# Optimization experiments

Measured on AMD Instinct MI355X. Metric: run time of the kernel, lower is better.

The kernel has to match this reference:

```python
"""Hybrid YOCO-style decoder trunk: gated linear attention (GLA) self-decoder layer(s), then multi-head latent attention (MLA) cross-decoder layer(s) that all read ONE shared compressed K/V built from the residual stream after the last GLA layer.

Every layer: [half-step SwiGLU] -> [token mixer] -> [half-step SwiGLU] (Conformer macaron). Every sub-layer uses sandwich RMSNorm plus adaLN shift/scale/gate from a per-sequence conditioning vector c.
Inputs: x (BATCH, SEQ, D_MODEL) float32, c (BATCH, D_MODEL) float32, positions (BATCH, SEQ) int32, plus parameters.
Output: (BATCH, SEQ, D_MODEL).
"""
import jax, jax.numpy as jnp
from jax import lax

D_MODEL = 1024
BATCH = 8
SEQ = 4096
DEPTH = 2

N_A_LAYERS = DEPTH // 2
N_B_LAYERS = DEPTH - N_A_LAYERS
N_SUBLAYERS = 3
GLA_HEADS = 4
GLA_DK = D_MODEL // 2 // GLA_HEADS
GLA_DV = D_MODEL // GLA_HEADS
GLA_GATE_RANK = 16
GLA_TAU = 16.0
GLA_CHUNK = 64
MLA_HEADS = 8
QK_NOPE = 128
QK_ROPE = 64
V_HEAD = 128
KV_LORA = 256
Q_LORA = 384
ROPE_THETA = 10000.0
Q_BLOCK = 128
D_FF = 2816
EPS = 1e-6
MAX_POS_OFFSET = 1024


def rmsnorm(x, g):
    xf = x.astype(jnp.float32)
    y = xf * lax.rsqrt(jnp.mean(xf * xf, axis=-1, keepdims=True) + EPS)
    return (y * g.astype(jnp.float32)).astype(x.dtype)


def swiglu(h, w_gu, w_down):
    gate, up = jnp.split(h @ w_gu, 2, axis=-1)
    return (jax.nn.silu(gate) * up) @ w_down


def sublayer(x, shift, scale, gate, g_pre, g_post, fn, res_weight):
    h = rmsnorm(x, g_pre) * (1 + scale[:, None, :]) + shift[:, None, :]
    return x + res_weight * gate[:, None, :] * rmsnorm(fn(h), g_post)


def rope_tables(positions):
    inv_freq = ROPE_THETA ** (-jnp.arange(0, QK_ROPE, 2, dtype=jnp.float32) / QK_ROPE)
    ang = positions.astype(jnp.float32)[..., None] * inv_freq
    return jnp.cos(ang), jnp.sin(ang)


def apply_rope(x, cos, sin):
    cos = cos.astype(x.dtype)
    sin = sin.astype(x.dtype)
    x1, x2 = jnp.split(x, 2, axis=-1)
    return jnp.concatenate([x1 * cos - x2 * sin, x1 * sin + x2 * cos], axis=-1)


def gla_chunked(q, k, v, log_a):
    '''Causal gated linear attention, S_t = diag(a_t) S_{t-1} + k_t^T v_t, o_t = q_t S_t.
    q, k, log_a: (B, S, H, DK); v: (B, S, H, DV). Chunkwise: intra-chunk quadratic, inter-chunk state scan.'''
    B, S, H, DK = q.shape
    C = GLA_CHUNK
    N = S // C
    f32 = jnp.float32

    def chunks(t):
        return t.astype(f32).reshape(B, N, C, H, t.shape[-1]).transpose(0, 3, 1, 2, 4)

    q, k, v, log_a = chunks(q) * DK ** -0.5, chunks(k), chunks(v), chunks(log_a)
    b = jnp.cumsum(log_a, axis=3)
    b_last = b[:, :, :, -1:, :]
    q_dec = q * jnp.exp(b)
    k_dec = k * jnp.exp(-b)
    causal = jnp.tril(jnp.ones((C, C), dtype=bool))
    att = jnp.where(causal, jnp.einsum('bhnid,bhnjd->bhnij', q_dec, k_dec), 0.0)
    o_intra = jnp.einsum('bhnij,bhnjv->bhniv', att, v)
    upd = jnp.einsum('bhncd,bhncv->bhndv', k * jnp.exp(b_last - b), v)
    decay = jnp.exp(b_last[:, :, :, 0, :])

    def step(state, inp):
        dec, u = inp
        return dec[..., None] * state + u, state

    s0 = jnp.zeros((B, H, DK, v.shape[-1]), f32)
    _, states = lax.scan(step, s0, (jnp.moveaxis(decay, 2, 0), jnp.moveaxis(upd, 2, 0)))
    states = jnp.moveaxis(states, 0, 2)
    o = o_intra + jnp.einsum('bhncd,bhndv->bhncv', q_dec, states)
    return o.transpose(0, 2, 3, 1, 4).reshape(B, S, H, v.shape[-1])


def gla_mixer(h, w_in, w_gate_up, b_gate, g_out, w_out):
    B, S, _ = h.shape
    kd = GLA_HEADS * GLA_DK
    vd = GLA_HEADS * GLA_DV
    q, k, v, g_low, r = jnp.split(h @ w_in, [kd, 2 * kd, 2 * kd + vd, 2 * kd + vd + GLA_GATE_RANK], axis=-1)
    log_a = jax.nn.log_sigmoid((g_low @ w_gate_up + b_gate).astype(jnp.float32)) / GLA_TAU
    o = gla_chunked(q.reshape(B, S, GLA_HEADS, GLA_DK), k.reshape(B, S, GLA_HEADS, GLA_DK),
                    v.reshape(B, S, GLA_HEADS, GLA_DV), log_a.reshape(B, S, GLA_HEADS, GLA_DK))
    o = rmsnorm(o, g_out).astype(h.dtype).reshape(B, S, vd)
    return (o * jax.nn.silu(r)) @ w_out


def mla_shared_kv(h, w_kv_a, g_kv, w_kv_b, cos, sin):
    '''Shared key/value side of MLA: compressed latent, per-head keys/values, decoupled rotary key.'''
    B, S, _ = h.shape
    c_kv, k_pe = jnp.split(h @ w_kv_a, [KV_LORA], axis=-1)
    c_kv = rmsnorm(c_kv, g_kv)
    k_rope = apply_rope(k_pe, cos, sin)
    kv = (c_kv @ w_kv_b).reshape(B, S, MLA_HEADS, QK_NOPE + V_HEAD)
    k_nope, v = jnp.split(kv, [QK_NOPE], axis=-1)
    return k_nope, k_rope, v


def mla_mixer(h, k_nope, k_rope, v, w_dq, g_q, w_uq, w_out, cos, sin):
    B, S, _ = h.shape
    c_q = rmsnorm(h @ w_dq, g_q)
    q = (c_q @ w_uq).reshape(B, S, MLA_HEADS, QK_NOPE + QK_ROPE)
    q_nope, q_rope = jnp.split(q, [QK_NOPE], axis=-1)
    q_rope = apply_rope(q_rope, cos[:, :, None, :], sin[:, :, None, :])
    scale = (QK_NOPE + QK_ROPE) ** -0.5
    nb = S // Q_BLOCK
    qn_blocks = q_nope.reshape(B, nb, Q_BLOCK, MLA_HEADS, QK_NOPE).transpose(1, 0, 2, 3, 4)
    qr_blocks = q_rope.reshape(B, nb, Q_BLOCK, MLA_HEADS, QK_ROPE).transpose(1, 0, 2, 3, 4)
    key_pos = jnp.arange(S)
    neg = jnp.finfo(jnp.float32).min

    def attend(args):
        qn, qr, blk = args
        s = (jnp.einsum('bqhd,bkhd->bhqk', qn, k_nope) +
             jnp.einsum('bqhr,bkr->bhqk', qr, k_rope)).astype(jnp.float32) * scale
        q_pos = blk * Q_BLOCK + jnp.arange(Q_BLOCK)
        s = jnp.where(key_pos[None, :] <= q_pos[:, None], s, neg)
        p = jax.nn.softmax(s, axis=-1).astype(v.dtype)
        return jnp.einsum('bhqk,bkhv->bqhv', p, v)

    o = lax.map(attend, (qn_blocks, qr_blocks, jnp.arange(nb)))
    o = o.transpose(1, 0, 2, 3, 4).reshape(B, S, MLA_HEADS * V_HEAD)
    return o @ w_out


def setup_inputs(seed: int = 0) -> dict:
    key = jax.random.key(seed)
    ks = jax.random.split(key, 24)
    D = D_MODEL
    f32 = jnp.float32

    def w(k, shape, fan_in):
        return jax.random.normal(k, shape, f32) * fan_in ** -0.5

    def gain(k, shape):
        return 1.0 + 0.1 * jax.random.normal(k, shape, f32)

    def bias(k, shape):
        return 0.01 * jax.random.normal(k, shape, f32)

    gla_in_cols = 2 * GLA_HEADS * GLA_DK + 2 * GLA_HEADS * GLA_DV + GLA_GATE_RANK
    offsets = jax.random.randint(ks[2], (BATCH, 1), 0, MAX_POS_OFFSET, dtype=jnp.int32)
    return {
        'x': jax.random.normal(ks[0], (BATCH, SEQ, D), f32),
        'c': jax.random.normal(ks[1], (BATCH, D), f32),
        'positions': offsets + jnp.arange(SEQ, dtype=jnp.int32)[None, :],
        'cond_w': w(ks[3], (DEPTH, D, 3 * N_SUBLAYERS * D), D),
        'cond_b': bias(ks[4], (DEPTH, 3 * N_SUBLAYERS * D)),
        'norm_g': gain(ks[5], (DEPTH, N_SUBLAYERS, 2, D)),
        'ffn_w_gu': w(ks[6], (DEPTH, 2, D, 2 * D_FF), D),
        'ffn_w_down': w(ks[7], (DEPTH, 2, D_FF, D), D_FF),
        'gla_w_in': w(ks[8], (N_A_LAYERS, D, gla_in_cols), D),
        'gla_w_gate_up': w(ks[9], (N_A_LAYERS, GLA_GATE_RANK, GLA_HEADS * GLA_DK), GLA_GATE_RANK),
        'gla_b_gate': 0.1 * jax.random.normal(ks[10], (N_A_LAYERS, GLA_HEADS * GLA_DK), f32),
        'gla_g_out': gain(ks[11], (N_A_LAYERS, GLA_DV)),
        'gla_w_out': w(ks[12], (N_A_LAYERS, GLA_HEADS * GLA_DV, D), GLA_HEADS * GLA_DV),
        'kv_g_in': gain(ks[13], (D,)),
        'kv_cond_w': w(ks[14], (D, 2 * D), D),
        'kv_cond_b': bias(ks[15], (2 * D,)),
        'mla_w_kv_a': w(ks[16], (D, KV_LORA + QK_ROPE), D),
        'mla_g_kv': gain(ks[17], (KV_LORA,)),
        'mla_w_kv_b': w(ks[18], (KV_LORA, MLA_HEADS * (QK_NOPE + V_HEAD)), KV_LORA),
        'mla_w_dq': w(ks[19], (N_B_LAYERS, D, Q_LORA), D),
        'mla_g_q': gain(ks[20], (N_B_LAYERS, Q_LORA)),
        'mla_w_uq': w(ks[21], (N_B_LAYERS, Q_LORA, MLA_HEADS * (QK_NOPE + QK_ROPE)), Q_LORA),
        'mla_w_out': w(ks[22], (N_B_LAYERS, MLA_HEADS * V_HEAD, D), MLA_HEADS * V_HEAD),
    }


def reference(x, c, positions, cond_w, cond_b, norm_g, ffn_w_gu, ffn_w_down,
              gla_w_in, gla_w_gate_up, gla_b_gate, gla_g_out, gla_w_out,
              kv_g_in, kv_cond_w, kv_cond_b, mla_w_kv_a, mla_g_kv, mla_w_kv_b,
              mla_w_dq, mla_g_q, mla_w_uq, mla_w_out):
    cos, sin = rope_tables(positions)
    c_act = jax.nn.silu(c)
    k_nope = k_rope = v_shared = None
    for layer in range(DEPTH):
        mods = jnp.split(c_act @ cond_w[layer] + cond_b[layer], 3 * N_SUBLAYERS, axis=-1)
        g = norm_g[layer]
        x = sublayer(x, mods[0], mods[1], mods[2], g[0, 0], g[0, 1],
                     lambda h: swiglu(h, ffn_w_gu[layer, 0], ffn_w_down[layer, 0]), 0.5)
        if layer < N_A_LAYERS:
            i = layer
            x = sublayer(x, mods[3], mods[4], mods[5], g[1, 0], g[1, 1],
                         lambda h: gla_mixer(h, gla_w_in[i], gla_w_gate_up[i], gla_b_gate[i],
                                             gla_g_out[i], gla_w_out[i]), 1.0)
        else:
            i = layer - N_A_LAYERS
            x = sublayer(x, mods[3], mods[4], mods[5], g[1, 0], g[1, 1],
                         lambda h: mla_mixer(h, k_nope, k_rope, v_shared, mla_w_dq[i], mla_g_q[i],
                                             mla_w_uq[i], mla_w_out[i], cos, sin), 1.0)
        x = sublayer(x, mods[6], mods[7], mods[8], g[2, 0], g[2, 1],
                     lambda h: swiglu(h, ffn_w_gu[layer, 1], ffn_w_down[layer, 1]), 0.5)
        if layer == N_A_LAYERS - 1:
            kv_shift, kv_scale = jnp.split(c_act @ kv_cond_w + kv_cond_b, 2, axis=-1)
            h_kv = rmsnorm(x, kv_g_in) * (1 + kv_scale[:, None, :]) + kv_shift[:, None, :]
            k_nope, k_rope, v_shared = mla_shared_kv(h_kv, mla_w_kv_a, mla_g_kv, mla_w_kv_b, cos, sin)
    return x
```

## Files before the change

### kernel.hip

```cpp
#include <hip/hip_runtime.h>
#include <hip/hip_cooperative_groups.h>
#include <cstdio>
namespace cg = cooperative_groups;

#define LAS __attribute__((address_space(3)))
#define DI __device__ __forceinline__
typedef unsigned short bf16_t;
typedef short bf16x8 __attribute__((ext_vector_type(8)));
typedef float f32x2 __attribute__((ext_vector_type(2)));
typedef float f32x4 __attribute__((ext_vector_type(4)));
typedef float f32x16 __attribute__((ext_vector_type(16)));
typedef unsigned u32x2 __attribute__((ext_vector_type(2)));
typedef unsigned u32x4 __attribute__((ext_vector_type(4)));
typedef __bf16 bf16v2 __attribute__((ext_vector_type(2)));

#ifndef MULTI_LAUNCH
#define MULTI_LAUNCH 0
#endif
#ifndef DUP_MASK
#define DUP_MASK 0u
#endif

constexpr int T = 32768, D = 1024, SEQ = 4096, NB = 8, DFF = 2816;
constexpr int NTHREADS = 512;
constexpr int LDS_BYTES = 131072 + 16;
constexpr float EPS = 1e-6f;
enum { PH_PRO = 0, PH_ROW0, PH_A_G1, PH_A_G2, PH_ROW1, PH_GIN, PH_GLA_CHUNK, PH_GLA_SCAN, PH_GLA_GATE, PH_GOUT, PH_ROW2, PH_B_G1, PH_B_G2, PH_ROW3,
       PH_KVA, PH_C_G1, PH_C_G2, PH_ROW4, PH_DQ_KVB, PH_CQ, PH_UQ, PH_ATTN, PH_MOUT, PH_ROW5, PH_D_G1, PH_D_G2, PH_ROW6, NPH };

constexpr size_t SZ_WGU = (size_t)5632 * 1024 * 2, SZ_WDN = (size_t)1024 * 2816 * 2, SZ_WGIN = (size_t)3328 * 1024 * 2;
constexpr size_t OFF_BAR = 0;
constexpr size_t OFF_WGU = 16384;
constexpr size_t OFF_WDN = OFF_WGU + SZ_WGU;
constexpr size_t OFF_WGIN = OFF_WDN + SZ_WDN;
constexpr size_t OFF_WGOUT = OFF_WGIN + SZ_WGIN;
constexpr size_t OFF_WKVA = OFF_WGOUT + (size_t)1024 * 1024 * 2;
constexpr size_t OFF_WKVB = OFF_WKVA + (size_t)512 * 1024 * 2;
constexpr size_t OFF_WDQ = OFF_WKVB + (size_t)2048 * 256 * 2;
constexpr size_t OFF_WUQ = OFF_WDQ + (size_t)512 * 1024 * 2;
constexpr size_t OFF_WMOUT = OFF_WUQ + (size_t)1536 * 384 * 2;
constexpr size_t OFF_MODS = OFF_WMOUT + (size_t)1024 * 1024 * 2;
constexpr size_t OFF_KVMODS = OFF_MODS + (size_t)2 * 8 * 9216 * 4;
constexpr size_t OFF_COS = OFF_KVMODS + (size_t)8 * 2048 * 4;
constexpr size_t OFF_SIN = OFF_COS + (size_t)T * 32 * 4;
constexpr size_t OFF_GLOW = OFF_SIN + (size_t)T * 32 * 4;
constexpr size_t OFF_CKVN = OFF_GLOW + (size_t)T * 16 * 4;
constexpr size_t OFF_KROPE = OFF_CKVN + (size_t)T * 256 * 2;
constexpr size_t OFF_H = OFF_KROPE + (size_t)T * 64 * 2;
constexpr size_t OFF_Y = OFF_H + (size_t)T * 1024 * 2;
constexpr size_t OFF_BIG = OFF_Y + (size_t)T * 1024 * 4;
constexpr size_t SZ_BIG = (size_t)T * 2048 * 2 + (size_t)T * 1536 * 2;
constexpr size_t OFF_VTA = OFF_BIG + (size_t)T * 3328 * 2;
constexpr size_t OFF_DEC = OFF_VTA + (size_t)1536 * 32768;
constexpr size_t WS_END = (OFF_DEC + (size_t)2048 * 512 > OFF_BIG + SZ_BIG) ? OFF_DEC + (size_t)2048 * 512 : OFF_BIG + SZ_BIG;
static_assert(WS_END <= (size_t)536870912, "workspace");
static_assert(SZ_BIG >= (size_t)T * 3328 * 2 && SZ_BIG >= (size_t)T * 2816 * 2, "big");

struct Prm {
    const float* x; const float* c; const int* pos; const float* cond_w; const float* cond_b; const float* norm_g;
    const float* ffn_gu; const float* ffn_dn; const float* gla_w_in; const float* gla_w_gate_up; const float* gla_b_gate;
    const float* gla_g_out; const float* gla_w_out; const float* kv_g_in; const float* kv_cond_w; const float* kv_cond_b;
    const float* w_kv_a; const float* g_kv; const float* w_kv_b; const float* w_dq; const float* g_q; const float* w_uq; const float* w_mout;
    float* out; unsigned char* ws; int ph_lo, ph_hi;
};

DI float bf2f(unsigned short b) { return __uint_as_float(((unsigned)b) << 16); }
DI unsigned pk2(float lo, float hi) { f32x2 v = {lo, hi}; bf16v2 b = __builtin_convertvector(v, bf16v2); return __builtin_bit_cast(unsigned, b); }
DI bf16_t f2bf(float f) { return (bf16_t)(pk2(f, 0.f) & 0xffffu); }
DI float lo_f(unsigned u) { return __uint_as_float(u << 16); }
DI float hi_f(unsigned u) { return __uint_as_float(u & 0xffff0000u); }
DI float wave_sum(float v) {
#pragma unroll
    for (int o = 32; o > 0; o >>= 1) v += __shfl_xor(v, o);
    return v;
}
DI float silu_f(float v) { return v / (1.f + __expf(-v)); }
DI int crow(int reg, int hf) { return (reg & 3) + 8 * (reg >> 2) + 4 * hf; }
DI int lthread() { int t = threadIdx.x; asm volatile("" : "+v"(t)); return t; }
DI int lblock() { int t = blockIdx.x; asm volatile("" : "+s"(t)); return t; }
#define MFMA32(a, b, c) __builtin_amdgcn_mfma_f32_32x32x16_bf16((a), (b), (c), 0, 0, 0)

namespace pg8 {
constexpr int BM = 256, BK = 64, HALF = 128, HTB = HALF * BK * 2, STAGE_BYTES = 8 * HTB, NXCD = 8, WGM = 8;
DI int lds_byte(int r, int c) { const int st = (r >> 4) * 2 + (c >> 5), rr = r & 15, cc = c & 31, ob = rr * 64 + cc * 2; return st * 1024 + (ob ^ (((ob >> 9) & 1) << 5)); }
DI void stage_rc(int b, int& R, int& C) { const int st = b / 1024, sb = b % 1024, swz = sb ^ (((sb >> 9) & 1) << 5); R = (st >> 1) * 16 + swz / 64; C = (st & 1) * 32 + (swz % 64) / 2; }
DI int perm32(int rho) { const int n = rho >> 4, i = rho & 15; return 8 * (i >> 2) + 4 * n + (i & 3); }

struct Unit { int pm, pn; };
struct Gemm { const bf16_t* A; const bf16_t* Bt; int M, N, K; };

struct StaticOrder {
    int nM, nN, nwg, G, c;
    DI void init(int M, int N, int G_, int c_) { nM = M / BM; nN = N / BM; nwg = nM * nN; G = G_; c = c_; }
    DI bool next(int i, Unit& u) const {
        const long L = (long)i * G + c; if (L >= nwg) return false;
        int wgid = (int)L; { const int q = nwg / NXCD, r = nwg % NXCD, xcd = wgid % NXCD, off = wgid / NXCD; wgid = (xcd < r ? xcd * (q + 1) : r * (q + 1) + (xcd - r) * q) + off; }
        const int nig = WGM * nN, gid = wgid / nig, fm = gid * WGM, gsz = (nM - fm) < WGM ? (nM - fm) : WGM;
        u.pm = fm + ((wgid % nig) % gsz); u.pn = (wgid % nig) / gsz; return true;
    }
};

struct EpiF32 {
    static constexpr bool PERM = false;
    float* C; int ldc;
    DI void operator()(const f32x4 (&acc)[2][2][4][2], const Unit& u, int wr, int wc, int fr, int fq) const {
        const int row0 = u.pm * BM + wr * 64 + fr, col0 = u.pn * BM + wc * 32 + 4 * fq;
#pragma unroll
        for (int ai = 0; ai < 2; ++ai)
#pragma unroll
            for (int m = 0; m < 4; ++m) { float* rowp = C + (size_t)(row0 + ai * HALF + m * 16) * ldc + col0;
#pragma unroll
                for (int bj = 0; bj < 2; ++bj)
#pragma unroll
                    for (int n = 0; n < 2; ++n) *(f32x4*)(rowp + bj * HALF + n * 16) = acc[ai][bj][m][n]; }
    }
};
struct EpiBf16 {
    static constexpr bool PERM = true;
    bf16_t* O; int ldc; float* glow; int glow_pn;
    DI void operator()(const f32x4 (&acc)[2][2][4][2], const Unit& u, int wr, int wc, int fr, int fq) const {
        const int row0 = u.pm * BM + wr * 64 + fr, col0 = u.pn * BM + wc * 32 + 8 * fq;
        const bool gl = (glow != nullptr) && (u.pn == glow_pn) && (wc == 0) && (fq < 2);
#pragma unroll
        for (int ai = 0; ai < 2; ++ai)
#pragma unroll
            for (int m = 0; m < 4; ++m) { const int row = row0 + ai * HALF + m * 16; bf16_t* rowp = O + (size_t)row * ldc + col0;
#pragma unroll
                for (int bj = 0; bj < 2; ++bj) { const f32x4 v0 = acc[ai][bj][m][0], v1 = acc[ai][bj][m][1];
                    u32x4 pk; pk[0] = pk2(v0[0], v0[1]); pk[1] = pk2(v0[2], v0[3]); pk[2] = pk2(v1[0], v1[1]); pk[3] = pk2(v1[2], v1[3]);
                    *(u32x4*)(rowp + bj * HALF) = pk;
                    if (bj == 0 && gl) { *(f32x4*)(glow + (size_t)row * 16 + 8 * fq) = v0; *(f32x4*)(glow + (size_t)row * 16 + 8 * fq + 4) = v1; } } }
    }
};
struct EpiSwiglu {
    static constexpr bool PERM = true;
    bf16_t* O;
    DI void operator()(const f32x4 (&acc)[2][2][4][2], const Unit& u, int wr, int wc, int fr, int fq) const {
        const int row0 = u.pm * BM + wr * 64 + fr, col0 = u.pn * HALF + wc * 32 + 8 * fq;
#pragma unroll
        for (int ai = 0; ai < 2; ++ai)
#pragma unroll
            for (int m = 0; m < 4; ++m) { bf16_t* rowp = O + (size_t)(row0 + ai * HALF + m * 16) * DFF + col0;
                const f32x4 g0 = acc[ai][0][m][0], g1 = acc[ai][0][m][1], u0 = acc[ai][1][m][0], u1 = acc[ai][1][m][1];
                u32x4 pk;
                pk[0] = pk2(silu_f(g0[0]) * u0[0], silu_f(g0[1]) * u0[1]); pk[1] = pk2(silu_f(g0[2]) * u0[2], silu_f(g0[3]) * u0[3]);
                pk[2] = pk2(silu_f(g1[0]) * u1[0], silu_f(g1[1]) * u1[1]); pk[3] = pk2(silu_f(g1[2]) * u1[2], silu_f(g1[3]) * u1[3]);
                *(u32x4*)rowp = pk; }
    }
};

template <class Epi>
DI void gemm_phase(LAS unsigned char* lds, const Gemm g, const StaticOrder& S, const Epi& E) {
    const int tid = lthread(), wid = __builtin_amdgcn_readfirstlane(tid >> 6), lane = tid & 63, wr = wid >> 2, wc = wid & 3, fr = lane & 15, fq = lane >> 4;
    const int K = g.K, nt = K / BK;
    unsigned voffA[2], voffB[2];
#pragma unroll
    for (int i = 0; i < 2; ++i) { int R, C; stage_rc(tid * 16 + i * 8192, R, C); const int Rb = Epi::PERM ? ((R & ~31) + perm32(R & 31)) : R;
        voffA[i] = (unsigned)(R * K + C) * 2u; voffB[i] = (unsigned)(Rb * K + C) * 2u; }
    const size_t kstep = (size_t)(BK * 2);
    const size_t hstep = (size_t)HALF * K * 2;
    const size_t tstep = 2 * hstep;
    const unsigned ldsw = (unsigned)wid * 1024u;
    const int aoff = lds_byte(wr * 64 + fr, fq * 8), boff = lds_byte(wc * 32 + fr, fq * 8);
#define PG8_SA(b, h) (((b) * 2 + (h)) * HTB)
#define PG8_SB(b, h) ((4 + (b) * 2 + (h)) * HTB)
#define PG8_STAGE(bufoff, gbase, voff) do { _Pragma("unroll") for (int _i = 0; _i < 2; ++_i) \
        __builtin_amdgcn_global_load_lds((const unsigned*)((const char*)(gbase) + (voff)[_i]), (LAS unsigned*)(lds + (bufoff) + ldsw + _i * 8192), 16, 0, 0); } while (0)
#define PG8_LDA(dst, b, h) do { _Pragma("unroll") for (int m = 0; m < 4; ++m) _Pragma("unroll") for (int k = 0; k < 2; ++k) dst[m][k] = *(const LAS bf16x8*)(lds + PG8_SA(b, h) + aoff + m * 2048 + k * 1024); } while (0)
#define PG8_LDB(dst, b, h) do { _Pragma("unroll") for (int n = 0; n < 2; ++n) _Pragma("unroll") for (int k = 0; k < 2; ++k) dst[n][k] = *(const LAS bf16x8*)(lds + PG8_SB(b, h) + boff + n * 2048 + k * 1024); } while (0)
#define PG8_MMA(ai, bj, At, Bt) do { __builtin_amdgcn_s_setprio(1); _Pragma("unroll") for (int m = 0; m < 4; ++m) _Pragma("unroll") for (int n = 0; n < 2; ++n) _Pragma("unroll") for (int k = 0; k < 2; ++k) \
        acc[ai][bj][m][n] = __builtin_amdgcn_mfma_f32_16x16x32_bf16(Bt[n][k], At[m][k], acc[ai][bj][m][n], 0, 0, 0); __builtin_amdgcn_s_setprio(0); } while (0)
#define PG8_WAIT_V(n) asm volatile("s_waitcnt vmcnt(" #n ")" ::: "memory")
#define PG8_WAIT_L(n) asm volatile("s_waitcnt lgkmcnt(" #n ")" ::: "memory")
#define PG8_BAR __builtin_amdgcn_s_barrier()
#define PG8_SCHED __builtin_amdgcn_sched_barrier(0)
    Unit cur, nxt; int ui = 0;
    if (!S.next(0, cur)) return;
    f32x4 acc[2][2][4][2];
#pragma unroll
    for (int a = 0; a < 2; ++a)
#pragma unroll
        for (int b = 0; b < 2; ++b)
#pragma unroll
            for (int m = 0; m < 4; ++m)
#pragma unroll
                for (int n = 0; n < 2; ++n) acc[a][b][m][n] = (f32x4){0.f, 0.f, 0.f, 0.f};
    bf16x8 At[4][2], B0[2][2], B1[2][2];
    const char* cA = (const char*)g.A + (size_t)cur.pm * tstep; const char* cB = (const char*)g.Bt + (size_t)cur.pn * tstep;
    PG8_STAGE(PG8_SB(0, 0), cB, voffB); PG8_STAGE(PG8_SA(0, 0), cA, voffA); PG8_STAGE(PG8_SB(0, 1), cB + hstep, voffB); PG8_STAGE(PG8_SA(0, 1), cA + hstep, voffA);
    if (wr == 1) PG8_BAR;
    PG8_WAIT_V(4); PG8_BAR;
    PG8_STAGE(PG8_SB(1, 0), cB + kstep, voffB); PG8_STAGE(PG8_SA(1, 0), cA + kstep, voffA); PG8_STAGE(PG8_SB(1, 1), cB + hstep + kstep, voffB);
    PG8_WAIT_V(6); PG8_BAR;
    for (;;) {
        const bool has_next = S.next(ui + 1, nxt);
        const char* nA = has_next ? (const char*)g.A + (size_t)nxt.pm * tstep : cA; const char* nB = has_next ? (const char*)g.Bt + (size_t)nxt.pn * tstep : cB;
        for (int t = 0; t < nt; t += 2) {
            const bool last = (t == nt - 2);
            const char* a1 = cA + (size_t)(t + 1) * kstep;
            const char* a2 = last ? nA : cA + (size_t)(t + 2) * kstep; const char* b2 = last ? nB : cB + (size_t)(t + 2) * kstep;
            const char* a3 = a2 + kstep; const char* b3 = b2 + kstep;
            PG8_LDB(B0, 0, 0); PG8_SCHED; PG8_LDA(At, 0, 0); PG8_STAGE(PG8_SA(1, 1), a1 + hstep, voffA);
            PG8_WAIT_L(8); PG8_BAR; PG8_WAIT_L(0); PG8_MMA(0, 0, At, B0); PG8_BAR; PG8_SCHED;
            PG8_LDB(B1, 0, 1); PG8_STAGE(PG8_SB(0, 0), b2, voffB);
            PG8_BAR; PG8_WAIT_L(0); PG8_MMA(0, 1, At, B1); PG8_BAR;
            PG8_LDA(At, 0, 1); PG8_STAGE(PG8_SA(0, 0), a2, voffA);
            PG8_BAR; PG8_WAIT_L(0); PG8_MMA(1, 0, At, B0); PG8_BAR; PG8_SCHED;
            PG8_STAGE(PG8_SB(0, 1), b2 + hstep, voffB);
            PG8_WAIT_V(6); PG8_BAR; PG8_MMA(1, 1, At, B1); PG8_BAR;
            PG8_LDB(B0, 1, 0); PG8_SCHED; PG8_LDA(At, 1, 0); PG8_STAGE(PG8_SA(0, 1), a2 + hstep, voffA);
            PG8_WAIT_L(8); PG8_BAR; PG8_WAIT_L(0); PG8_MMA(0, 0, At, B0); PG8_BAR; PG8_SCHED;
            PG8_LDB(B1, 1, 1); PG8_STAGE(PG8_SB(1, 0), b3, voffB);
            PG8_BAR; PG8_WAIT_L(0); PG8_MMA(0, 1, At, B1); PG8_BAR;
            PG8_LDA(At, 1, 1); PG8_STAGE(PG8_SA(1, 0), a3, voffA);
            PG8_BAR; PG8_WAIT_L(0); PG8_MMA(1, 0, At, B0); PG8_BAR; PG8_SCHED;
            PG8_STAGE(PG8_SB(1, 1), b3 + hstep, voffB);
            PG8_WAIT_V(6); PG8_BAR; PG8_MMA(1, 1, At, B1); PG8_BAR;
        }
        E(acc, cur, wr, wc, fr, fq);
        if (!has_next) break;
#pragma unroll
        for (int a = 0; a < 2; ++a)
#pragma unroll
            for (int b = 0; b < 2; ++b)
#pragma unroll
                for (int m = 0; m < 4; ++m)
#pragma unroll
                    for (int n = 0; n < 2; ++n) acc[a][b][m][n] = (f32x4){0.f, 0.f, 0.f, 0.f};
        cur = nxt; cA = nA; cB = nB; ++ui;
    }
    PG8_WAIT_V(0);
    if (wr == 0) PG8_BAR;
    PG8_BAR;
#undef PG8_SA
#undef PG8_SB
#undef PG8_STAGE
#undef PG8_LDA
#undef PG8_LDB
#undef PG8_MMA
#undef PG8_WAIT_V
#undef PG8_WAIT_L
#undef PG8_BAR
#undef PG8_SCHED
}
}

enum { WM_ID = 0, WM_GU, WM_GIN, WM_LIM320, WM_LIM384 };
DI int wmap(int mode, int r) {
    switch (mode) {
        case WM_GU: { const int t = r >> 8, w = r & 255; return w < 128 ? t * 128 + w : DFF + t * 128 + (w - 128); }
        case WM_GIN: return r < 2048 ? r : (r < 3072 ? r + 16 : (r < 3088 ? r - 1024 : -1));
        case WM_LIM320: return r < 320 ? r : -1;
        case WM_LIM384: return r < 384 ? r : -1;
        default: return r;
    }
}
DI void convert_w(LAS unsigned char* lds, const float* __restrict__ src, int K, int N, bf16_t* __restrict__ dst, int Nd, int mode) {
    LAS float* tile = (LAS float*)lds;
    const int tid = lthread(), ntk = K >> 6, ntiles = (Nd >> 6) * ntk;
    const int lk = tid >> 3, lj = (tid & 7) * 8;
    const int sj = tid >> 3, sk = (tid & 7) * 8;
    for (int t = lblock(); t < ntiles; t += gridDim.x) {
        const int r0 = (t / ntk) << 6, k0 = (t % ntk) << 6;
        const int n0 = wmap(mode, r0 + lj), n7 = wmap(mode, r0 + lj + 7);
        const float* sp = src + (size_t)(k0 + lk) * N;
        if (n0 >= 0 && n7 == n0 + 7 && ((N & 3) == 0) && ((n0 & 3) == 0)) {
            const f32x4 a = *(const f32x4*)(sp + n0), b = *(const f32x4*)(sp + n0 + 4);
            tile[lk * 65 + lj] = a[0]; tile[lk * 65 + lj + 1] = a[1]; tile[lk * 65 + lj + 2] = a[2]; tile[lk * 65 + lj + 3] = a[3];
            tile[lk * 65 + lj + 4] = b[0]; tile[lk * 65 + lj + 5] = b[1]; tile[lk * 65 + lj + 6] = b[2]; tile[lk * 65 + lj + 7] = b[3];
        } else {
#pragma unroll
            for (int j = 0; j < 8; ++j) { const int n = wmap(mode, r0 + lj + j); tile[lk * 65 + lj + j] = (n >= 0) ? sp[n] : 0.f; }
        }
        __syncthreads();
        { u32x4 pk;
#pragma unroll
          for (int j2 = 0; j2 < 4; ++j2) pk[j2] = pk2(tile[(sk + 2 * j2) * 65 + sj], tile[(sk + 2 * j2 + 1) * 65 + sj]);
          *(u32x4*)(dst + (size_t)(r0 + sj) * K + k0 + sk) = pk; }
        __syncthreads();
    }
}
DI void convert_ffn(LAS unsigned char* lds, const Prm& p, int l, int f) {
    const int idx = l * 2 + f;
    convert_w(lds, p.ffn_gu + (size_t)idx * 1024 * 5632, 1024, 5632, (bf16_t*)(p.ws + OFF_WGU), 5632, WM_GU);
    convert_w(lds, p.ffn_dn + (size_t)idx * 2816 * 1024, 2816, 1024, (bf16_t*)(p.ws + OFF_WDN), 1024, WM_ID);
}

DI void mods_phase(LAS unsigned char* lds, const Prm& p) {
    LAS float* cact = (LAS float*)lds;
    LAS float* red = (LAS float*)(lds + 32768);
    const int tid = lthread();
    for (int i = tid; i < 8192; i += NTHREADS) cact[i] = silu_f(p.c[i]);
    __syncthreads();
    float* mods = (float*)(p.ws + OFF_MODS); float* kvm = (float*)(p.ws + OFF_KVMODS);
    for (int item = lblock(); item < 320; item += gridDim.x) {
        const int col0 = item * 64;
        const float* W; int N, cc; const float* bias; float* out; int obs;
        if (col0 < 18432) { const int l = col0 / 9216; cc = col0 - l * 9216; W = p.cond_w + (size_t)l * 1024 * 9216; N = 9216; bias = p.cond_b + l * 9216; out = mods + (size_t)l * 8 * 9216; obs = 9216; }
        else { cc = col0 - 18432; W = p.kv_cond_w; N = 2048; bias = p.kv_cond_b; out = kvm; obs = 2048; }
        const int j = tid & 63, kg = tid >> 6;
        float a0 = 0.f, a1 = 0.f, a2 = 0.f, a3 = 0.f, a4 = 0.f, a5 = 0.f, a6 = 0.f, a7 = 0.f;
        const float* wp = W + (size_t)(kg * 128) * N + cc + j;
#pragma unroll 4
        for (int k = 0; k < 128; ++k) { const float w = wp[(size_t)k * N]; const int kk = kg * 128 + k;
            a0 += cact[kk] * w; a1 += cact[1024 + kk] * w; a2 += cact[2048 + kk] * w; a3 += cact[3072 + kk] * w;
            a4 += cact[4096 + kk] * w; a5 += cact[5120 + kk] * w; a6 += cact[6144 + kk] * w; a7 += cact[7168 + kk] * w; }
        red[(kg * 8 + 0) * 64 + j] = a0; red[(kg * 8 + 1) * 64 + j] = a1; red[(kg * 8 + 2) * 64 + j] = a2; red[(kg * 8 + 3) * 64 + j] = a3;
        red[(kg * 8 + 4) * 64 + j] = a4; red[(kg * 8 + 5) * 64 + j] = a5; red[(kg * 8 + 6) * 64 + j] = a6; red[(kg * 8 + 7) * 64 + j] = a7;
        __syncthreads();
        { const int b = tid >> 6; float s = bias[cc + j];
#pragma unroll
          for (int q = 0; q < 8; ++q) s += red[(q * 8 + b) * 64 + j];
          out[(size_t)b * obs + cc + j] = s; }
        __syncthreads();
    }
}
DI void rope_tables(const Prm& p) {
    float* COS = (float*)(p.ws + OFF_COS); float* SIN = (float*)(p.ws + OFF_SIN);
    const int gt = lblock() * NTHREADS + lthread(), nth = gridDim.x * NTHREADS;
    for (int idx = gt; idx < T * 32; idx += nth) {
        const int t = idx >> 5, i = idx & 31;
        const float inv = powf(10000.f, -(float)(2 * i) / 64.f);
        const float ang = (float)p.pos[t] * inv;
        COS[idx] = cosf(ang); SIN[idx] = sinf(ang);
    }
}

struct RowP {
    const float* xin; const bf16_t* y; float* xout; float rw; const float* gate; int gate_bs; const float* g_post;
    const float* g1; const float* sh1; const float* sc1; int bs1; bf16_t* h1;
    const float* g2; const float* sh2; const float* sc2; int bs2; bf16_t* h2;
};
DI void rowwise_phase(const RowP& a) {
    const int tidx_ = lthread(); const int lane = tidx_ & 63, gw = lblock() * 8 + (tidx_ >> 6), nw = gridDim.x * 8;
    for (int row = gw; row < T; row += nw) {
        const int b = row >> 12;
        f32x4 xv[4];
#pragma unroll
        for (int i = 0; i < 4; ++i) xv[i] = *(const f32x4*)(a.xin + (size_t)row * D + i * 256 + lane * 4);
        if (a.y) {
            f32x4 yv[4]; float ss = 0.f;
#pragma unroll
            for (int i = 0; i < 4; ++i) { const u32x2 yr = *(const u32x2*)(a.y + (size_t)row * D + i * 256 + lane * 4);
                yv[i][0] = lo_f(yr[0]); yv[i][1] = hi_f(yr[0]); yv[i][2] = lo_f(yr[1]); yv[i][3] = hi_f(yr[1]);
                ss += yv[i][0] * yv[i][0] + yv[i][1] * yv[i][1] + yv[i][2] * yv[i][2] + yv[i][3] * yv[i][3]; }
            ss = wave_sum(ss);
            const float rstd = rsqrtf(ss * (1.f / D) + EPS) * a.rw;
#pragma unroll
            for (int i = 0; i < 4; ++i) { const int col = i * 256 + lane * 4;
                const f32x4 gt = *(const f32x4*)(a.gate + (size_t)b * a.gate_bs + col), gp = *(const f32x4*)(a.g_post + col);
                xv[i] = xv[i] + gt * (yv[i] * rstd) * gp;
                *(f32x4*)(a.xout + (size_t)row * D + col) = xv[i]; }
        }
        if (a.h1) {
            float ss = 0.f;
#pragma unroll
            for (int i = 0; i < 4; ++i) ss += xv[i][0] * xv[i][0] + xv[i][1] * xv[i][1] + xv[i][2] * xv[i][2] + xv[i][3] * xv[i][3];
            ss = wave_sum(ss);
            const float rstd = rsqrtf(ss * (1.f / D) + EPS);
#pragma unroll
            for (int i = 0; i < 4; ++i) { const int col = i * 256 + lane * 4;
                const f32x4 g = *(const f32x4*)(a.g1 + col), sc = *(const f32x4*)(a.sc1 + (size_t)b * a.bs1 + col), sh = *(const f32x4*)(a.sh1 + (size_t)b * a.bs1 + col);
                const f32x4 hv = (xv[i] * rstd) * g * (sc + 1.f) + sh;
                u32x2 pk; pk[0] = pk2(hv[0], hv[1]); pk[1] = pk2(hv[2], hv[3]);
                *(u32x2*)(a.h1 + (size_t)row * D + col) = pk; }
            if (a.h2) {
#pragma unroll
                for (int i = 0; i < 4; ++i) { const int col = i * 256 + lane * 4;
                    const f32x4 g = *(const f32x4*)(a.g2 + col), sc = *(const f32x4*)(a.sc2 + (size_t)b * a.bs2 + col), sh = *(const f32x4*)(a.sh2 + (size_t)b * a.bs2 + col);
                    const f32x4 hv = (xv[i] * rstd) * g * (sc + 1.f) + sh;
                    u32x2 pk; pk[0] = pk2(hv[0], hv[1]); pk[1] = pk2(hv[2], hv[3]);
                    *(u32x2*)(a.h2 + (size_t)row * D + col) = pk; }
            }
        }
    }
}

DI void ckv_phase(const Prm& p) {
    const float* raw = (const float*)(p.ws + OFF_Y); bf16_t* ckvn = (bf16_t*)(p.ws + OFF_CKVN); bf16_t* krope = (bf16_t*)(p.ws + OFF_KROPE);
    const float* COS = (const float*)(p.ws + OFF_COS); const float* SIN = (const float*)(p.ws + OFF_SIN);
    const int tidx_ = lthread(); const int lane = tidx_ & 63, gw = lblock() * 8 + (tidx_ >> 6), nw = gridDim.x * 8;
    for (int row = gw; row < T; row += nw) {
        const f32x4 v = *(const f32x4*)(raw + (size_t)row * 512 + lane * 4);
        float ss = wave_sum(v[0] * v[0] + v[1] * v[1] + v[2] * v[2] + v[3] * v[3]);
        const float rstd = rsqrtf(ss * (1.f / 256.f) + EPS);
        const f32x4 g = *(const f32x4*)(p.g_kv + lane * 4);
        u32x2 pk; pk[0] = pk2(v[0] * rstd * g[0], v[1] * rstd * g[1]); pk[1] = pk2(v[2] * rstd * g[2], v[3] * rstd * g[3]);
        *(u32x2*)(ckvn + (size_t)row * 256 + lane * 4) = pk;
        if (lane < 32) {
            const float x1 = raw[(size_t)row * 512 + 256 + lane], x2 = raw[(size_t)row * 512 + 288 + lane];
            const float c = COS[(size_t)row * 32 + lane], s = SIN[(size_t)row * 32 + lane];
            krope[(size_t)row * 64 + lane] = f2bf(x1 * c - x2 * s);
            krope[(size_t)row * 64 + 32 + lane] = f2bf(x1 * s + x2 * c);
        }
    }
}
DI void cq_phase(const Prm& p) {
    const float* raw = (const float*)(p.ws + OFF_Y); bf16_t* cqn = (bf16_t*)(p.ws + OFF_Y + (size_t)T * 512 * 4);
    const int tidx_ = lthread(); const int lane = tidx_ & 63, gw = lblock() * 8 + (tidx_ >> 6), nw = gridDim.x * 8;
    for (int row = gw; row < T; row += nw) {
        f32x2 v[3]; float ss = 0.f;
#pragma unroll
        for (int i = 0; i < 3; ++i) { v[i] = *(const f32x2*)(raw + (size_t)row * 512 + i * 128 + lane * 2); ss += v[i][0] * v[i][0] + v[i][1] * v[i][1]; }
        ss = wave_sum(ss);
        const float rstd = rsqrtf(ss * (1.f / 384.f) + EPS);
#pragma unroll
        for (int i = 0; i < 3; ++i) { const f32x2 g = *(const f32x2*)(p.g_q + i * 128 + lane * 2);
            *(unsigned*)(cqn + (size_t)row * 384 + i * 128 + lane * 2) = pk2(v[i][0] * rstd * g[0], v[i][1] * rstd * g[1]); }
    }
}
DI void gla_gate_phase(const Prm& p) {
    const float* og = (const float*)(p.ws + OFF_Y); const bf16_t* proj = (const bf16_t*)(p.ws + OFF_BIG); bf16_t* hout = (bf16_t*)(p.ws + OFF_H);
    const float* oint = (const float*)(p.ws + OFF_BIG);
    const int tidx_ = lthread(); const int lane = tidx_ & 63, gw = lblock() * 8 + (tidx_ >> 6), nw = gridDim.x * 8;
    for (int row = gw; row < T; row += nw) {
        f32x4 v[4]; float ss = 0.f;
#pragma unroll
        for (int i = 0; i < 4; ++i) { v[i] = *(const f32x4*)(og + (size_t)row * D + lane * 16 + i * 4) + *(const f32x4*)(oint + (size_t)row * 1664 + lane * 16 + i * 4);
            ss += v[i][0] * v[i][0] + v[i][1] * v[i][1] + v[i][2] * v[i][2] + v[i][3] * v[i][3]; }
#pragma unroll
        for (int o = 8; o > 0; o >>= 1) ss += __shfl_xor(ss, o);
        const float rstd = rsqrtf(ss * (1.f / 256.f) + EPS);
        const u32x4 r0 = *(const u32x4*)(proj + (size_t)row * 3328 + 2048 + lane * 16), r1 = *(const u32x4*)(proj + (size_t)row * 3328 + 2048 + lane * 16 + 8);
        const int gc = (lane & 15) * 16;
        u32x4 o0, o1;
#pragma unroll
        for (int i = 0; i < 4; ++i) {
            const f32x4 g = *(const f32x4*)(p.gla_g_out + gc + i * 4);
            const unsigned ra = (i < 2) ? r0[2 * i] : r1[2 * (i - 2)], rb = (i < 2) ? r0[2 * i + 1] : r1[2 * (i - 2) + 1];
            const float e0 = v[i][0] * rstd * g[0] * silu_f(lo_f(ra)), e1 = v[i][1] * rstd * g[1] * silu_f(hi_f(ra));
            const float e2 = v[i][2] * rstd * g[2] * silu_f(lo_f(rb)), e3 = v[i][3] * rstd * g[3] * silu_f(hi_f(rb));
            if (i < 2) { o0[2 * i] = pk2(e0, e1); o0[2 * i + 1] = pk2(e2, e3); } else { o1[2 * (i - 2)] = pk2(e0, e1); o1[2 * (i - 2) + 1] = pk2(e2, e3); }
        }
        *(u32x4*)(hout + (size_t)row * D + lane * 16) = o0; *(u32x4*)(hout + (size_t)row * D + lane * 16 + 8) = o1;
    }
}

DI bf16_t* gla_vt_ptr(unsigned char* ws, int ci) { return (bf16_t*)(ci < 1536 ? ws + OFF_VTA + (size_t)ci * 32768 : ws + OFF_CKVN + (size_t)(ci - 1536) * 32768); }
DI void gla_chunk_phase(LAS unsigned char* lds, const Prm& p) {
    const int tid = lthread(), wid = __builtin_amdgcn_readfirstlane(tid >> 6), lane = tid & 63, r = lane & 31, hf = lane >> 5;
    LAS float* GL = (LAS float*)(lds);
    LAS float* LA = (LAS float*)(lds + 4096);
    LAS unsigned char* ATT = lds + 4096;
    LAS float* SEG = (LAS float*)(lds + 36864);
    LAS float* BL = (LAS float*)(lds + 38912);
    LAS unsigned char* QD = lds + 39424;
    LAS unsigned char* KD = lds + 56832;
    LAS unsigned char* KUT = lds + 74240;
    LAS unsigned char* VTs = lds + 92672;
    const bf16_t* proj = (const bf16_t*)(p.ws + OFF_BIG); const float* glow = (const float*)(p.ws + OFF_GLOW); float* og = (float*)(p.ws + OFF_Y);
    bf16_t* QDg = (bf16_t*)(p.ws + OFF_H); bf16_t* KUTg = (bf16_t*)(p.ws + OFF_H + (size_t)2048 * 16384); float* DECg = (float*)(p.ws + OFF_DEC);
    const float qscale = 0.08838834764831845f;
    const int seg = tid >> 7, c = tid & 127;
    const int kp = tid >> 4, kc8 = tid & 15;
    const int vpp = tid >> 5, vc8 = tid & 31;
    const int grow = tid >> 2, gc4 = tid & 3;
    for (int ci = lblock(); ci < 2048; ci += gridDim.x) {
        const int b = ci >> 8, h = (ci >> 6) & 3, n = ci & 63;
        const size_t t0 = (size_t)b * SEQ + (size_t)n * 64;
        float wg[16];
#pragma unroll
        for (int q = 0; q < 16; ++q) wg[q] = p.gla_w_gate_up[q * 512 + h * 128 + c];
        const float bg = p.gla_b_gate[h * 128 + c];
        u32x4 qraw[2], kraw[2], vraw[4]; f32x4 glraw = {0.f, 0.f, 0.f, 0.f};
#pragma unroll
        for (int i = 0; i < 2; ++i) { const bf16_t* rp = proj + (t0 + 2 * kp + i) * 3328 + h * 128 + kc8 * 8; qraw[i] = *(const u32x4*)rp; kraw[i] = *(const u32x4*)(rp + 512); }
#pragma unroll
        for (int i = 0; i < 4; ++i) vraw[i] = *(const u32x4*)(proj + (t0 + 2 * vpp + (i & 1) + 32 * (i >> 1)) * 3328 + 1024 + h * 256 + vc8 * 8);
        if (tid < 256) glraw = *(const f32x4*)(glow + (t0 + grow) * 16 + gc4 * 4);
        if (tid < 256) *(LAS f32x4*)(GL + grow * 16 + gc4 * 4) = glraw;
        __syncthreads();
        float bs[16]; float run = 0.f;
#pragma unroll
        for (int i = 0; i < 16; ++i) { const int row = seg * 16 + i; float z = bg;
            const f32x4 g0 = *(const LAS f32x4*)(GL + row * 16), g1 = *(const LAS f32x4*)(GL + row * 16 + 4), g2 = *(const LAS f32x4*)(GL + row * 16 + 8), g3 = *(const LAS f32x4*)(GL + row * 16 + 12);
            z += g0[0] * wg[0] + g0[1] * wg[1] + g0[2] * wg[2] + g0[3] * wg[3] + g1[0] * wg[4] + g1[1] * wg[5] + g1[2] * wg[6] + g1[3] * wg[7]
               + g2[0] * wg[8] + g2[1] * wg[9] + g2[2] * wg[10] + g2[3] * wg[11] + g3[0] * wg[12] + g3[1] * wg[13] + g3[2] * wg[14] + g3[3] * wg[15];
            const float ls = fminf(z, 0.f) - __logf(1.f + __expf(-fabsf(z)));
            run += ls * 0.0625f; bs[i] = run; }
        SEG[seg * 128 + c] = run;
        __syncthreads();
        { float off = 0.f;
#pragma unroll
          for (int s = 0; s < 3; ++s) off += (s < seg) ? SEG[s * 128 + c] : 0.f;
#pragma unroll
          for (int i = 0; i < 16; ++i) LA[(seg * 16 + i) * 128 + c] = bs[i] + off;
          if (seg == 3) BL[c] = bs[15] + off; }
        __syncthreads();
        {
            const f32x4 l0 = *(const LAS f32x4*)(BL + kc8 * 8), l1 = *(const LAS f32x4*)(BL + kc8 * 8 + 4);
            f32x4 ba0 = *(const LAS f32x4*)(LA + (2 * kp) * 128 + kc8 * 8), ba1 = *(const LAS f32x4*)(LA + (2 * kp) * 128 + kc8 * 8 + 4);
            f32x4 bb0 = *(const LAS f32x4*)(LA + (2 * kp + 1) * 128 + kc8 * 8), bb1 = *(const LAS f32x4*)(LA + (2 * kp + 1) * 128 + kc8 * 8 + 4);
            u32x4 qd0, kd0, qd1, kd1;
            const int kcol = (kp ^ ((kc8 & 7) << 2)) * 4;
#pragma unroll
            for (int j2 = 0; j2 < 4; ++j2) {
                const float bl_a = (j2 < 2) ? l0[2 * j2] : l1[2 * (j2 - 2)], bl_b = (j2 < 2) ? l0[2 * j2 + 1] : l1[2 * (j2 - 2) + 1];
                const float a_a = (j2 < 2) ? ba0[2 * j2] : ba1[2 * (j2 - 2)], a_b = (j2 < 2) ? ba0[2 * j2 + 1] : ba1[2 * (j2 - 2) + 1];
                const float b_a = (j2 < 2) ? bb0[2 * j2] : bb1[2 * (j2 - 2)], b_b = (j2 < 2) ? bb0[2 * j2 + 1] : bb1[2 * (j2 - 2) + 1];
                const float q0a = lo_f(qraw[0][j2]), q0b = hi_f(qraw[0][j2]), k0a = lo_f(kraw[0][j2]), k0b = hi_f(kraw[0][j2]);
                const float q1a = lo_f(qraw[1][j2]), q1b = hi_f(qraw[1][j2]), k1a = lo_f(kraw[1][j2]), k1b = hi_f(kraw[1][j2]);
                qd0[j2] = pk2(q0a * qscale * __expf(a_a), q0b * qscale * __expf(a_b)); kd0[j2] = pk2(k0a * __expf(-a_a), k0b * __expf(-a_b));
                qd1[j2] = pk2(q1a * qscale * __expf(b_a), q1b * qscale * __expf(b_b)); kd1[j2] = pk2(k1a * __expf(-b_a), k1b * __expf(-b_b));
                *(LAS unsigned*)(KUT + (kc8 * 8 + 2 * j2) * 144 + kcol) = pk2(k0a * __expf(bl_a - a_a), k1a * __expf(bl_a - b_a));
                *(LAS unsigned*)(KUT + (kc8 * 8 + 2 * j2 + 1) * 144 + kcol) = pk2(k0b * __expf(bl_b - a_b), k1b * __expf(bl_b - b_b));
            }
            *(LAS u32x4*)(QD + ((2 * kp) * 136 + kc8 * 8) * 2) = qd0; *(LAS u32x4*)(KD + ((2 * kp) * 136 + kc8 * 8) * 2) = kd0;
            *(LAS u32x4*)(QD + ((2 * kp + 1) * 136 + kc8 * 8) * 2) = qd1; *(LAS u32x4*)(KD + ((2 * kp + 1) * 136 + kc8 * 8) * 2) = kd1;
        }
        {
            const int vcol0 = (vpp ^ ((vc8 & 7) << 2)) * 4, vcol1 = ((vpp + 16) ^ ((vc8 & 7) << 2)) * 4;
#pragma unroll
            for (int j2 = 0; j2 < 4; ++j2) {
                *(LAS unsigned*)(VTs + (vc8 * 8 + 2 * j2) * 144 + vcol0) = (vraw[0][j2] & 0xffffu) | (vraw[1][j2] << 16);
                *(LAS unsigned*)(VTs + (vc8 * 8 + 2 * j2 + 1) * 144 + vcol0) = (vraw[0][j2] >> 16) | (vraw[1][j2] & 0xffff0000u);
                *(LAS unsigned*)(VTs + (vc8 * 8 + 2 * j2) * 144 + vcol1) = (vraw[2][j2] & 0xffffu) | (vraw[3][j2] << 16);
                *(LAS unsigned*)(VTs + (vc8 * 8 + 2 * j2 + 1) * 144 + vcol1) = (vraw[2][j2] >> 16) | (vraw[3][j2] & 0xffff0000u); }
        }
        __syncthreads();
        if (wid < 4) {
            const int ti = wid >> 1, tj = wid & 1;
            f32x16 acc;
#pragma unroll
            for (int q = 0; q < 16; ++q) acc[q] = 0.f;
            if (tj <= ti) {
#pragma unroll
                for (int ks = 0; ks < 8; ++ks) {
                    const bf16x8 a = *(const LAS bf16x8*)(QD + ((32 * ti + r) * 136 + ks * 16 + 8 * hf) * 2);
                    const bf16x8 bb = *(const LAS bf16x8*)(KD + ((32 * tj + r) * 136 + ks * 16 + 8 * hf) * 2);
                    acc = MFMA32(a, bb, acc); }
            }
#pragma unroll
            for (int q = 0; q < 16; ++q) { const int i = 32 * ti + crow(q, hf), j = 32 * tj + r;
                const float v = (j <= i) ? acc[q] : 0.f;
                *(LAS bf16_t*)(ATT + (i * 72 + j) * 2) = f2bf(v); }
        }
        {
#pragma unroll
            for (int i = 0; i < 2; ++i) { const int e = tid + 512 * i, row = e >> 4, c8 = e & 15;
                *(u32x4*)(QDg + (size_t)ci * 8192 + row * 128 + c8 * 8) = *(const LAS u32x4*)(QD + (row * 136 + c8 * 8) * 2); }
#pragma unroll
            for (int i = 0; i < 2; ++i) { const int e = tid + 512 * i, row = e >> 3, c8 = e & 7;
                *(u32x4*)(KUTg + (size_t)ci * 8192 + row * 64 + c8 * 8) = *(const LAS u32x4*)(KUT + row * 144 + 16 * (c8 ^ ((row >> 3) & 7))); }
            bf16_t* vtg = gla_vt_ptr(p.ws, ci);
#pragma unroll
            for (int i = 0; i < 4; ++i) { const int e = tid + 512 * i, row = e >> 3, c8 = e & 7;
                *(u32x4*)(vtg + row * 64 + c8 * 8) = *(const LAS u32x4*)(VTs + row * 144 + 16 * (c8 ^ ((row >> 3) & 7))); }
            if (tid < 32) { const f32x4 bl = *(const LAS f32x4*)(BL + tid * 4); f32x4 d; d[0] = __expf(bl[0]); d[1] = __expf(bl[1]); d[2] = __expf(bl[2]); d[3] = __expf(bl[3]);
                *(f32x4*)(DECg + (size_t)ci * 128 + tid * 4) = d; }
        }
        __syncthreads();
        {
            f32x16 acc0, acc1;
#pragma unroll
            for (int q = 0; q < 16; ++q) { acc0[q] = 0.f; acc1[q] = 0.f; }
            const int dv = 32 * wid + r, sw = (dv >> 3) & 7;
#pragma unroll
            for (int ks = 0; ks < 4; ++ks) {
                const bf16x8 a0 = *(const LAS bf16x8*)(ATT + (r * 72 + ks * 16 + 8 * hf) * 2);
                const bf16x8 a1 = *(const LAS bf16x8*)(ATT + ((32 + r) * 72 + ks * 16 + 8 * hf) * 2);
                const bf16x8 bb = *(const LAS bf16x8*)(VTs + dv * 144 + 16 * ((2 * ks + hf) ^ sw));
                acc0 = MFMA32(a0, bb, acc0); acc1 = MFMA32(a1, bb, acc1); }
#pragma unroll
            for (int q = 0; q < 16; ++q) { og[(t0 + crow(q, hf)) * D + h * 256 + dv] = acc0[q]; og[(t0 + 32 + crow(q, hf)) * D + h * 256 + dv] = acc1[q]; }
        }
        __syncthreads();
    }
}

DI void gla_scan_phase(LAS unsigned char* lds, const Prm& p) {
    const int tid = lthread(), wid = __builtin_amdgcn_readfirstlane(tid >> 6), lane = tid & 63, r = lane & 31, hf = lane >> 5;
    constexpr int BUF = 36352;
    float* oint = (float*)(p.ws + OFF_BIG);
    const bf16_t* QDg = (const bf16_t*)(p.ws + OFF_H); const bf16_t* KUTg = (const bf16_t*)(p.ws + OFF_H + (size_t)2048 * 16384); const float* DECg = (const float*)(p.ws + OFF_DEC);
    for (int item = lblock(); item < 256; item += gridDim.x) {
        const int bh = item >> 3, sl = item & 7;
        const int b = bh >> 2, h = bh & 3;
        const int ci0 = bh * 64;
        const int dv = 32 * sl + r;
        f32x16 S[4];
#pragma unroll
        for (int t = 0; t < 4; ++t)
#pragma unroll
            for (int q = 0; q < 16; ++q) S[t][q] = 0.f;
        u32x4 sq[2], sk[2]; f32x4 sd = {0.f, 0.f, 0.f, 0.f}; bf16x8 vf[4], vfn[4];
        const int qrow = tid >> 4, qc8 = tid & 15;
        const int krow = tid >> 3, kc8 = tid & 7;
#define SCAN_LOAD(ci_) do { const bf16_t* qg_ = QDg + (size_t)(ci_) * 8192; const bf16_t* kg_ = KUTg + (size_t)(ci_) * 8192; \
        sq[0] = *(const u32x4*)(qg_ + qrow * 128 + qc8 * 8); sq[1] = *(const u32x4*)(qg_ + (qrow + 32) * 128 + qc8 * 8); \
        sk[0] = *(const u32x4*)(kg_ + krow * 64 + kc8 * 8); sk[1] = *(const u32x4*)(kg_ + (krow + 64) * 64 + kc8 * 8); \
        if (tid < 32) sd = *(const f32x4*)(DECg + (size_t)(ci_) * 128 + tid * 4); } while (0)
#define SCAN_STORE(buf_) do { LAS unsigned char* b_ = lds + (buf_) * BUF; \
        *(LAS u32x4*)(b_ + (qrow * 136 + qc8 * 8) * 2) = sq[0]; *(LAS u32x4*)(b_ + ((qrow + 32) * 136 + qc8 * 8) * 2) = sq[1]; \
        *(LAS u32x4*)(b_ + 17408 + (krow * 72 + kc8 * 8) * 2) = sk[0]; *(LAS u32x4*)(b_ + 17408 + ((krow + 64) * 72 + kc8 * 8) * 2) = sk[1]; \
        if (tid < 32) *(LAS f32x4*)(b_ + 35840 + tid * 16) = sd; } while (0)
#define SCAN_VLOAD(dst, ci_) do { const bf16_t* vg_ = gla_vt_ptr(p.ws, (ci_)) + dv * 64 + 8 * hf; \
        _Pragma("unroll") for (int ks = 0; ks < 4; ++ks) dst[ks] = *(const bf16x8*)(vg_ + ks * 16); } while (0)
        SCAN_LOAD(ci0); if (wid == 0) SCAN_VLOAD(vf, ci0); SCAN_STORE(0);
        __syncthreads();
        for (int n = 0; n < 64; ++n) {
            const int cur = n & 1;
            const bool more = (n + 1 < 64);
            if (more) { SCAN_LOAD(ci0 + n + 1); if (wid == 0) SCAN_VLOAD(vfn, ci0 + n + 1); }
            if (wid == 0) {
            const LAS unsigned char* qb = lds + cur * BUF; const LAS unsigned char* kb = qb + 17408; const LAS float* db = (const LAS float*)(qb + 35840);
            const size_t t0 = (size_t)b * SEQ + (size_t)n * 64;
            float* op = oint + t0 * 1664 + h * 256 + dv;
            f32x16 a0, a1;
#pragma unroll
            for (int q = 0; q < 16; ++q) { a0[q] = 0.f; a1[q] = 0.f; }
#pragma unroll
            for (int t = 0; t < 4; ++t)
#pragma unroll
                for (int s = 0; s < 2; ++s) {
                    u32x4 sp;
#pragma unroll
                    for (int j2 = 0; j2 < 4; ++j2) sp[j2] = pk2(S[t][8 * s + 2 * j2], S[t][8 * s + 2 * j2 + 1]);
                    const int dk0 = 32 * t + 16 * s + 4 * hf;
                    const u32x2 l0 = *(const LAS u32x2*)(qb + (r * 136 + dk0) * 2), h0 = *(const LAS u32x2*)(qb + (r * 136 + dk0 + 8) * 2);
                    const u32x2 l1 = *(const LAS u32x2*)(qb + ((32 + r) * 136 + dk0) * 2), h1 = *(const LAS u32x2*)(qb + ((32 + r) * 136 + dk0 + 8) * 2);
                    u32x4 f0, f1; f0[0] = l0[0]; f0[1] = l0[1]; f0[2] = h0[0]; f0[3] = h0[1]; f1[0] = l1[0]; f1[1] = l1[1]; f1[2] = h1[0]; f1[3] = h1[1];
                    a0 = MFMA32(__builtin_bit_cast(bf16x8, f0), __builtin_bit_cast(bf16x8, sp), a0);
                    a1 = MFMA32(__builtin_bit_cast(bf16x8, f1), __builtin_bit_cast(bf16x8, sp), a1); }
#pragma unroll
            for (int q = 0; q < 16; ++q) { op[(size_t)crow(q, hf) * 1664] = a0[q]; op[(size_t)(32 + crow(q, hf)) * 1664] = a1[q]; }
#pragma unroll
            for (int t = 0; t < 4; ++t) {
#pragma unroll
                for (int g = 0; g < 4; ++g) { const f32x4 d4 = *(const LAS f32x4*)(db + 32 * t + 8 * g + 4 * hf);
                    S[t][4 * g] *= d4[0]; S[t][4 * g + 1] *= d4[1]; S[t][4 * g + 2] *= d4[2]; S[t][4 * g + 3] *= d4[3]; }
#pragma unroll
                for (int ks = 0; ks < 4; ++ks) {
                    const bf16x8 a = *(const LAS bf16x8*)(kb + ((32 * t + r) * 72 + ks * 16 + 8 * hf) * 2);
                    S[t] = MFMA32(a, vf[ks], S[t]); }
            }
            }
            if (more) { SCAN_STORE(cur ^ 1);
#pragma unroll
                for (int ks = 0; ks < 4; ++ks) vf[ks] = vfn[ks]; }
            __syncthreads();
        }
#undef SCAN_LOAD
#undef SCAN_STORE
#undef SCAN_VLOAD
    }
}

DI void attn_phase(LAS unsigned char* lds, const Prm& p) {
    const int tid = lthread(), wid = __builtin_amdgcn_readfirstlane(tid >> 6), lane = tid & 63, r = lane & 31, hf = lane >> 5;
    constexpr int KT_STRIDE = 400, KT_BYTES = 64 * KT_STRIDE, VT_STRIDE = 144, VT_BYTES = 128 * VT_STRIDE;
    LAS unsigned char* KT = lds;
    LAS unsigned char* VT = lds + 2 * KT_BYTES;
    const bf16_t* Q = (const bf16_t*)(p.ws + OFF_BIG + (size_t)T * 2048 * 2); const bf16_t* KV = (const bf16_t*)(p.ws + OFF_BIG);
    const bf16_t* KR = (const bf16_t*)(p.ws + OFF_KROPE); bf16_t* AO = (bf16_t*)(p.ws + OFF_H);
    const float* COS = (const float*)(p.ws + OFF_COS); const float* SIN = (const float*)(p.ws + OFF_SIN);
    const float SC = 0.07216878364870322f * 1.4426950408889634f;
    for (int it = lblock(); it < 1024; it += gridDim.x) {
        const int pass = it >> 8, blk = it & 255, bh = blk & 63, g = blk >> 6;
        const int qt = (pass == 0) ? g : (pass == 1) ? 7 - g : (pass == 2) ? 8 + g : 15 - g;
        const int b = bh >> 3, h = bh & 7, q0 = qt * 256;
        const size_t tok0 = (size_t)b * SEQ;
        const int qpos = q0 + 32 * wid + r;
        const size_t qrow = tok0 + qpos;
        bf16x8 qf[12];
        { const bf16_t* qp = Q + qrow * 1536 + h * 192 + 8 * hf;
#pragma unroll
          for (int ks = 0; ks < 12; ++ks) qf[ks] = *(const bf16x8*)(qp + ks * 16);
#pragma unroll
          for (int pr = 0; pr < 2; ++pr) {
              const int i0 = 16 * pr + 8 * hf;
              const f32x4 c0 = *(const f32x4*)(COS + qrow * 32 + i0), c1 = *(const f32x4*)(COS + qrow * 32 + i0 + 4);
              const f32x4 s0 = *(const f32x4*)(SIN + qrow * 32 + i0), s1 = *(const f32x4*)(SIN + qrow * 32 + i0 + 4);
              bf16x8 x1v = qf[8 + pr], x2v = qf[10 + pr], o1, o2;
#pragma unroll
              for (int j = 0; j < 8; ++j) { const float cc = (j < 4) ? c0[j & 3] : c1[j & 3], ss = (j < 4) ? s0[j & 3] : s1[j & 3];
                  const float x1 = bf2f((unsigned short)x1v[j]), x2 = bf2f((unsigned short)x2v[j]);
                  o1[j] = (short)f2bf(x1 * cc - x2 * ss); o2[j] = (short)f2bf(x1 * ss + x2 * cc); }
              qf[8 + pr] = o1; qf[10 + pr] = o2; } }
        float m = -1e30f, l = 0.f;
        f32x16 O[4];
#pragma unroll
        for (int d = 0; d < 4; ++d)
#pragma unroll
            for (int q = 0; q < 16; ++q) O[d][q] = 0.f;
        const int nkt = 4 * (qt + 1);
        u32x4 kraw[3], vraw[2];
        const int kkey = tid >> 4, kc8 = tid & 15;
        const int rkey = tid >> 3, rc8 = tid & 7;
        const int vp = tid >> 4, vc8 = tid & 15;
        const int vrd0 = r * VT_STRIDE + 8 * ((hf) ^ (r >> 3)), vrd1 = r * VT_STRIDE + 8 * ((2 + hf) ^ (r >> 3));
const unsigned offk0 = (unsigned)(kkey * 2048 + kc8 * 8), offk1 = offk0 + 32u * 2048u, offr = (unsigned)(rkey * 64 + rc8 * 8);
        const unsigned offv0 = (unsigned)(2 * vp * 2048 + 128 + vc8 * 8), offv1 = offv0 + 2048u;
        const bf16_t* kvb0 = KV + tok0 * 2048 + h * 256; const bf16_t* krb0 = KR + tok0 * 64;
#define ATT_LOAD(kt_) do { const bf16_t* kvb_ = kvb0 + (size_t)(kt_) * 64 * 2048; const bf16_t* krb_ = krb0 + (size_t)(kt_) * 64 * 64; \
        kraw[0] = *(const u32x4*)(kvb_ + offk0); kraw[1] = *(const u32x4*)(kvb_ + offk1); \
        kraw[2] = *(const u32x4*)(krb_ + offr); \
        vraw[0] = *(const u32x4*)(kvb_ + offv0); vraw[1] = *(const u32x4*)(kvb_ + offv1); } while (0)
#define ATT_STORE(buf_) do { LAS unsigned char* kt_ = KT + (buf_) * KT_BYTES; LAS unsigned char* vt_ = VT + (buf_) * VT_BYTES; \
        *(LAS u32x4*)(kt_ + kkey * KT_STRIDE + kc8 * 16) = kraw[0]; *(LAS u32x4*)(kt_ + (kkey + 32) * KT_STRIDE + kc8 * 16) = kraw[1]; \
        *(LAS u32x4*)(kt_ + rkey * KT_STRIDE + 256 + rc8 * 16) = kraw[2]; \
        _Pragma("unroll") for (int j2 = 0; j2 < 4; ++j2) { \
            const unsigned lo_ = (vraw[0][j2] & 0xffffu) | (vraw[1][j2] << 16), hi_ = (vraw[0][j2] >> 16) | (vraw[1][j2] & 0xffff0000u); \
            *(LAS unsigned*)(vt_ + (vc8 * 8 + 2 * j2) * VT_STRIDE + 4 * (vp ^ (2 * vc8))) = lo_; \
            *(LAS unsigned*)(vt_ + (vc8 * 8 + 2 * j2 + 1) * VT_STRIDE + 4 * (vp ^ (2 * vc8))) = hi_; } } while (0)
        ATT_LOAD(0); ATT_STORE(0);
        __syncthreads();
        for (int kt = 0; kt < nkt; ++kt) {
            const int cur = kt & 1;
            const bool more = (kt + 1 < nkt);
            if (more) ATT_LOAD(kt + 1);
            const int kbase = kt * 64;
            if (kbase <= q0 + 32 * wid + 31) {
                const LAS unsigned char* ktb = KT + cur * KT_BYTES; const LAS unsigned char* vtb = VT + cur * VT_BYTES;
                f32x16 s0, s1;
#pragma unroll
                for (int q = 0; q < 16; ++q) { s0[q] = 0.f; s1[q] = 0.f; }
#pragma unroll
                for (int ks = 0; ks < 12; ++ks) {
                    const bf16x8 a0 = *(const LAS bf16x8*)(ktb + r * KT_STRIDE + ks * 32 + 16 * hf);
                    const bf16x8 a1 = *(const LAS bf16x8*)(ktb + (32 + r) * KT_STRIDE + ks * 32 + 16 * hf);
                    s0 = MFMA32(a0, qf[ks], s0); s1 = MFMA32(a1, qf[ks], s1);
                    }
                const bool diag = (kbase + 63 > q0 + 32 * wid);
                float mx = -1e30f;
#pragma unroll
                for (int q = 0; q < 16; ++q) {
                    float v0 = s0[q], v1 = s1[q];
                    if (diag) { const int key = kbase + crow(q, hf); if (key > qpos) v0 = -1e30f; if (key + 32 > qpos) v1 = -1e30f; }
                    s0[q] = v0; s1[q] = v1; mx = fmaxf(mx, fmaxf(v0, v1)); }
                mx = fmaxf(mx, __shfl_xor(mx, 32)) * SC;
                const float mn = fmaxf(m, mx), alpha = __builtin_amdgcn_exp2f(m - mn);
                const bool changed = __builtin_amdgcn_ballot_w64(mn > m) != 0ull;
                m = mn;
                float ls = 0.f;
#pragma unroll
                for (int q = 0; q < 16; ++q) { s0[q] = __builtin_amdgcn_exp2f(__builtin_fmaf(s0[q], SC, -mn)); s1[q] = __builtin_amdgcn_exp2f(__builtin_fmaf(s1[q], SC, -mn)); ls += s0[q] + s1[q]; }
                l = l * alpha + ls;
                if (changed) {
#pragma unroll
                    for (int d = 0; d < 4; ++d)
#pragma unroll
                        for (int q = 0; q < 16; ++q) O[d][q] *= alpha;
                }
                bf16x8 pb[2][2];
#pragma unroll
                for (int s = 0; s < 2; ++s) {
                    u32x4 t0, t1;
#pragma unroll
                    for (int j2 = 0; j2 < 4; ++j2) { t0[j2] = pk2(s0[8 * s + 2 * j2], s0[8 * s + 2 * j2 + 1]); t1[j2] = pk2(s1[8 * s + 2 * j2], s1[8 * s + 2 * j2 + 1]); }
                    pb[0][s] = __builtin_bit_cast(bf16x8, t0); pb[1][s] = __builtin_bit_cast(bf16x8, t1); }
#pragma unroll
                for (int d = 0; d < 4; ++d) {
#pragma unroll
                    for (int ksub = 0; ksub < 2; ++ksub)
#pragma unroll
                        for (int s = 0; s < 2; ++s) {
                            const int imm = d * 32 * VT_STRIDE + 32 * (((2 * ksub + s) ^ d) & 3);
                            const u32x2 lo = *(const LAS u32x2*)(vtb + vrd0 + imm);
                            const u32x2 hi = *(const LAS u32x2*)(vtb + vrd1 + imm);
                            u32x4 av; av[0] = lo[0]; av[1] = lo[1]; av[2] = hi[0]; av[3] = hi[1];
                            O[d] = MFMA32(__builtin_bit_cast(bf16x8, av), pb[ksub][s], O[d]); }
                }
            }
            if (more) ATT_STORE(cur ^ 1);
            __syncthreads();
        }
#undef ATT_LOAD
#undef ATT_STORE
        l += __shfl_xor(l, 32);
        const float inv = 1.f / l;
#pragma unroll
        for (int d = 0; d < 4; ++d)
#pragma unroll
            for (int g4 = 0; g4 < 4; ++g4) { u32x2 pk; pk[0] = pk2(O[d][4 * g4] * inv, O[d][4 * g4 + 1] * inv); pk[1] = pk2(O[d][4 * g4 + 2] * inv, O[d][4 * g4 + 3] * inv);
                *(u32x2*)(AO + qrow * D + h * 128 + 32 * d + 8 * g4 + 4 * hf) = pk; }
    }
}


#define XB_TMO      128
#define XB_XCNT(j)  (256  + 64 * (j))
#define XB_XSUB(j)  (1280 + 64 * (j))
#define XB_XGEN(j)  (2304 + 64 * (j))
#define XB_TOP      3328
#define XB_TOPGEN   3392
#define XCD_BAR_WORDS 3456
#define XB_SPIN_CAP (1u << 22)
DI unsigned xb_ld(unsigned* p)              { return __hip_atomic_load(p, __ATOMIC_RELAXED, __HIP_MEMORY_SCOPE_AGENT); }
DI unsigned xb_add(unsigned* p, unsigned v) { return __hip_atomic_fetch_add(p, v, __ATOMIC_RELAXED, __HIP_MEMORY_SCOPE_AGENT); }
DI unsigned xb_xcc_id() { return (unsigned)__builtin_amdgcn_s_getreg((3 << 11) | 20) & 0xFu; }
#define XB_SPIN(cond, bar) do { unsigned _sp = 0; while (cond) { __builtin_amdgcn_s_sleep(1); \
    if ((++_sp & 255u) == 0u) { if (xb_ld(&(bar)[XB_TMO])) break; if (_sp > XB_SPIN_CAP) { atomicAdd(&(bar)[XB_TMO], 1u); break; } } } } while (0)
struct XcdBarrier { unsigned* bar; unsigned x; volatile LAS unsigned* st; };
DI XcdBarrier xcd_barrier_post(unsigned* bar, volatile LAS unsigned* st) {
    XcdBarrier b; b.bar = bar; b.x = xb_xcc_id(); b.st = st;
    if (threadIdx.x == 0) (void)xb_add(&bar[XB_XCNT(b.x)], 1u);
    return b;
}
DI void xcd_barrier_complete(unsigned* bar, unsigned x, unsigned& nloc, unsigned& nx) {
    const unsigned G = gridDim.x * gridDim.y * gridDim.z;
    unsigned sum, cnt, mine, sp = 0u;
    for (;;) {
        sum = 0u; cnt = 0u; mine = 0u;
#pragma unroll
        for (unsigned j = 0; j < 16; ++j) { const unsigned c = xb_ld(&bar[XB_XCNT(j)]); sum += c; cnt += (c > 0u) ? 1u : 0u; mine = (j == x) ? c : mine; }
        if (sum == G) break;
        __builtin_amdgcn_s_sleep(1);
        if ((++sp & 255u) == 0u) { if (xb_ld(&bar[XB_TMO])) break; if (sp > XB_SPIN_CAP) { atomicAdd(&bar[XB_TMO], 1u); break; } }
    }
    nloc = mine > 0u ? mine : 1u; nx = cnt > 0u ? cnt : 1u;
}
DI void xcd_barrier(const XcdBarrier& b) {
    asm volatile("s_waitcnt vmcnt(0)" ::: "memory");
    __syncthreads();
    if (threadIdx.x == 0) {
        unsigned* bar = b.bar;
        __builtin_amdgcn_s_waitcnt(0);
        unsigned nloc = b.st[0], nx = b.st[1];
        if (nloc == 0u) { xcd_barrier_complete(bar, b.x, nloc, nx); b.st[0] = nloc; b.st[1] = nx; }
        const unsigned old = xb_add(&bar[XB_XSUB(b.x)], 1u);
        const unsigned gen = old / nloc;
        if (old + 1u == (gen + 1u) * nloc) {
            __builtin_amdgcn_fence(__ATOMIC_RELEASE, "agent");
            asm volatile("s_waitcnt vmcnt(0)" ::: "memory");
            const unsigned og = xb_add(&bar[XB_TOP], 1u);
            const unsigned tg = og / nx;
            if (og + 1u == (tg + 1u) * nx) xb_add(&bar[XB_TOPGEN], 1u);
            else XB_SPIN(xb_ld(&bar[XB_TOPGEN]) == tg, bar);
            __builtin_amdgcn_fence(__ATOMIC_ACQUIRE, "agent");
            xb_add(&bar[XB_XGEN(b.x)], 1u);
            asm volatile("s_waitcnt vmcnt(0)" ::: "memory");
        } else {
            XB_SPIN(xb_ld(&bar[XB_XGEN(b.x)]) == gen, bar);
            __builtin_amdgcn_fence(__ATOMIC_ACQUIRE, "agent");
            asm volatile("s_waitcnt vmcnt(0)" ::: "memory");
        }
    }
    __syncthreads();
}

__global__ void __launch_bounds__(NTHREADS) fwd_megakernel(Prm p) {
    extern __shared__ __attribute__((aligned(16))) unsigned char lds_raw[];
    LAS unsigned char* lds = (LAS unsigned char*)lds_raw;
    cg::grid_group grid = cg::this_grid();
    if (threadIdx.x < 4) ((LAS unsigned*)(lds + 131072))[threadIdx.x] = 0u;
    __syncthreads();
    XcdBarrier xbar = xcd_barrier_post((unsigned*)(p.ws + OFF_BAR), (volatile LAS unsigned*)(lds + 131072));
    unsigned char* ws = p.ws;
    float* mods = (float*)(ws + OFF_MODS); float* kvm = (float*)(ws + OFF_KVMODS);
    bf16_t* H = (bf16_t*)(ws + OFF_H); float* Y = (float*)(ws + OFF_Y); bf16_t* BIG = (bf16_t*)(ws + OFF_BIG);
    const int G = gridDim.x, cblk = lblock();
#pragma unroll 1
    for (int ph = p.ph_lo; ph < p.ph_hi; ++ph) {
#if DUP_MASK
      const int nrep = ((DUP_MASK >> ph) & 1u) ? 2 : 1;
#pragma unroll 1
      for (int rep = 0; rep < nrep; ++rep)
#endif
        switch (ph) {
        case PH_PRO: {
            mods_phase(lds, p);
            rope_tables(p);
            convert_w(lds, p.gla_w_in, 1024, 3088, (bf16_t*)(ws + OFF_WGIN), 3328, WM_GIN);
            convert_w(lds, p.gla_w_out, 1024, 1024, (bf16_t*)(ws + OFF_WGOUT), 1024, WM_ID);
            convert_w(lds, p.w_kv_a, 1024, 320, (bf16_t*)(ws + OFF_WKVA), 512, WM_LIM320);
            convert_w(lds, p.w_kv_b, 256, 2048, (bf16_t*)(ws + OFF_WKVB), 2048, WM_ID);
            convert_w(lds, p.w_dq, 1024, 384, (bf16_t*)(ws + OFF_WDQ), 512, WM_LIM384);
            convert_w(lds, p.w_uq, 384, 1536, (bf16_t*)(ws + OFF_WUQ), 1536, WM_ID);
            convert_w(lds, p.w_mout, 1024, 1024, (bf16_t*)(ws + OFF_WMOUT), 1024, WM_ID);
            convert_ffn(lds, p, 0, 0);
        } break;
        case PH_ROW0: case PH_ROW1: case PH_ROW2: case PH_ROW3: case PH_ROW4: case PH_ROW5: case PH_ROW6: {
            const int ps = (ph == PH_ROW0) ? -1 : (ph == PH_ROW1) ? 0 : (ph == PH_ROW2) ? 1 : (ph == PH_ROW3) ? 2 : (ph == PH_ROW4) ? 3 : (ph == PH_ROW5) ? 4 : 5;
            RowP a;
            a.xin = (ph <= PH_ROW1) ? p.x : p.out; a.y = nullptr; a.xout = p.out; a.rw = 0.f; a.gate = nullptr; a.gate_bs = 9216; a.g_post = nullptr;
            a.g1 = nullptr; a.sh1 = nullptr; a.sc1 = nullptr; a.bs1 = 9216; a.h1 = nullptr; a.g2 = nullptr; a.sh2 = nullptr; a.sc2 = nullptr; a.bs2 = 2048; a.h2 = nullptr;
            if (ps >= 0) { const int l = ps / 3, s = ps % 3; a.y = (const bf16_t*)Y; a.rw = (s == 1) ? 1.f : 0.5f;
                a.gate = mods + (size_t)l * 8 * 9216 + (3 * s + 2) * 1024; a.g_post = p.norm_g + ((l * 3 + s) * 2 + 1) * 1024; }
            const int pre = ps + 1;
            if (pre < 6) { const int l = pre / 3, s = pre % 3; a.h1 = H; a.g1 = p.norm_g + ((l * 3 + s) * 2) * 1024;
                a.sh1 = mods + (size_t)l * 8 * 9216 + (3 * s) * 1024; a.sc1 = mods + (size_t)l * 8 * 9216 + (3 * s + 1) * 1024; }
            if (ph == PH_ROW3) { a.h2 = BIG; a.g2 = p.kv_g_in; a.sh2 = kvm; a.sc2 = kvm + 1024; }
            rowwise_phase(a);
            if (ph == PH_ROW1) convert_ffn(lds, p, 0, 1);
            if (ph == PH_ROW3) convert_ffn(lds, p, 1, 0);
            if (ph == PH_ROW4) convert_ffn(lds, p, 1, 1);
        } break;
        case PH_A_G1: case PH_B_G1: case PH_C_G1: case PH_D_G1: {
            if (ph == PH_C_G1) ckv_phase(p);
            pg8::Gemm g{H, (const bf16_t*)(ws + OFF_WGU), T, 5632, 1024}; pg8::StaticOrder S; S.init(T, 5632, G, cblk);
            pg8::EpiSwiglu E{BIG};
            pg8::gemm_phase<pg8::EpiSwiglu>(lds, g, S, E);
        } break;
        case PH_KVA: {
            pg8::Gemm g{BIG, (const bf16_t*)(ws + OFF_WKVA), T, 512, 1024}; pg8::EpiF32 E{Y, 512}; pg8::StaticOrder S; S.init(T, 512, G, cblk);
            pg8::gemm_phase<pg8::EpiF32>(lds, g, S, E);
        } break;
        case PH_GIN: case PH_UQ: case PH_A_G2: case PH_B_G2: case PH_C_G2: case PH_D_G2: case PH_GOUT: case PH_MOUT: {
            pg8::Gemm g; pg8::EpiBf16 E;
            if (ph == PH_GIN) { g = pg8::Gemm{H, (const bf16_t*)(ws + OFF_WGIN), T, 3328, 1024}; E = pg8::EpiBf16{BIG, 3328, (float*)(ws + OFF_GLOW), 12}; }
            else if (ph == PH_UQ) { g = pg8::Gemm{(const bf16_t*)(ws + OFF_Y + (size_t)T * 512 * 4), (const bf16_t*)(ws + OFF_WUQ), T, 1536, 384}; E = pg8::EpiBf16{(bf16_t*)(ws + OFF_BIG + (size_t)T * 2048 * 2), 1536, nullptr, -1}; }
            else if (ph == PH_GOUT) { g = pg8::Gemm{H, (const bf16_t*)(ws + OFF_WGOUT), T, 1024, 1024}; E = pg8::EpiBf16{(bf16_t*)Y, 1024, nullptr, -1}; }
            else if (ph == PH_MOUT) { g = pg8::Gemm{H, (const bf16_t*)(ws + OFF_WMOUT), T, 1024, 1024}; E = pg8::EpiBf16{(bf16_t*)Y, 1024, nullptr, -1}; }
            else { g = pg8::Gemm{BIG, (const bf16_t*)(ws + OFF_WDN), T, 1024, 2816}; E = pg8::EpiBf16{(bf16_t*)Y, 1024, nullptr, -1}; }
            pg8::StaticOrder S; S.init(T, g.N, G, cblk);
            pg8::gemm_phase<pg8::EpiBf16>(lds, g, S, E);
        } break;
        case PH_GLA_CHUNK: gla_chunk_phase(lds, p); break;
        case PH_GLA_SCAN: gla_scan_phase(lds, p); break;
        case PH_GLA_GATE: gla_gate_phase(p); break;
        case PH_DQ_KVB: {
            { pg8::Gemm g{H, (const bf16_t*)(ws + OFF_WDQ), T, 512, 1024}; pg8::EpiF32 E{Y, 512}; pg8::StaticOrder S; S.init(T, 512, G, cblk);
              pg8::gemm_phase<pg8::EpiF32>(lds, g, S, E); }
            { pg8::Gemm g{(const bf16_t*)(ws + OFF_CKVN), (const bf16_t*)(ws + OFF_WKVB), T, 2048, 256}; pg8::EpiBf16 E{BIG, 2048, nullptr, -1}; pg8::StaticOrder S; S.init(T, 2048, G, cblk);
              pg8::gemm_phase<pg8::EpiBf16>(lds, g, S, E); }
        } break;
        case PH_CQ: cq_phase(p); break;
        case PH_ATTN: attn_phase(lds, p); break;
        default: break;
        }
        if (ph + 1 < p.ph_hi) { if (p.ph_hi > NPH) grid.sync(); else xcd_barrier(xbar); }
    }
}

extern "C" void kernel_launch(void* const* d_in, const int* in_sizes, int n_in, void* d_out, int out_size, void* d_ws, size_t ws_size, hipStream_t stream) {
    static int grid_blocks = 0;
    if (grid_blocks == 0) {
        if (n_in != 23 || ws_size < WS_END) { fprintf(stderr, "kernel_launch: unexpected n_in %d / ws %zu (need %zu)\n", n_in, ws_size, (size_t)WS_END); grid_blocks = -1; return; }
        int dev = 0, cus = 0, per_cu = 0;
        (void)hipGetDevice(&dev);
        (void)hipDeviceGetAttribute(&cus, hipDeviceAttributeMultiprocessorCount, dev);
        if (hipFuncSetAttribute((const void*)fwd_megakernel, hipFuncAttributeMaxDynamicSharedMemorySize, LDS_BYTES) != hipSuccess) { fprintf(stderr, "kernel_launch: hipFuncSetAttribute failed\n"); grid_blocks = -1; return; }
        if (hipOccupancyMaxActiveBlocksPerMultiprocessor(&per_cu, (const void*)fwd_megakernel, NTHREADS, LDS_BYTES) != hipSuccess || per_cu < 1) { fprintf(stderr, "kernel_launch: occupancy query says %d\n", per_cu); per_cu = 1; }
        (void)hipGetLastError();
        grid_blocks = cus * 1;
        fprintf(stderr, "kernel_launch: cus %d per_cu %d grid %d\n", cus, per_cu, grid_blocks);
    }
    if (grid_blocks < 0) return;
    Prm p{};
    p.x = (const float*)d_in[0]; p.c = (const float*)d_in[1]; p.pos = (const int*)d_in[2]; p.cond_w = (const float*)d_in[3]; p.cond_b = (const float*)d_in[4];
    p.norm_g = (const float*)d_in[5]; p.ffn_gu = (const float*)d_in[6]; p.ffn_dn = (const float*)d_in[7]; p.gla_w_in = (const float*)d_in[8];
    p.gla_w_gate_up = (const float*)d_in[9]; p.gla_b_gate = (const float*)d_in[10]; p.gla_g_out = (const float*)d_in[11]; p.gla_w_out = (const float*)d_in[12];
    p.kv_g_in = (const float*)d_in[13]; p.kv_cond_w = (const float*)d_in[14]; p.kv_cond_b = (const float*)d_in[15]; p.w_kv_a = (const float*)d_in[16];
    p.g_kv = (const float*)d_in[17]; p.w_kv_b = (const float*)d_in[18]; p.w_dq = (const float*)d_in[19]; p.g_q = (const float*)d_in[20];
    p.w_uq = (const float*)d_in[21]; p.w_mout = (const float*)d_in[22];
    p.out = (float*)d_out; p.ws = (unsigned char*)d_ws;
    (void)hipMemsetAsync((unsigned char*)d_ws + OFF_BAR, 0, 16384, stream);
#if MULTI_LAUNCH
    for (int ph = 0; ph < NPH; ++ph) {
        p.ph_lo = ph; p.ph_hi = ph + 1;
        hipLaunchKernelGGL(fwd_megakernel, dim3(grid_blocks), dim3(NTHREADS), LDS_BYTES, stream, p);
    }
#else
    p.ph_lo = 0; p.ph_hi = NPH;
    void* args[] = {&p};
    hipError_t e = hipLaunchCooperativeKernel((const void*)fwd_megakernel, dim3(grid_blocks), dim3(NTHREADS), args, LDS_BYTES, stream);
    if (e != hipSuccess) fprintf(stderr, "cooperative launch failed: %s (grid %d)\n", hipGetErrorString(e), grid_blocks);
#endif
}
```

Measured before the change: 4.456 ms.

## Keep residual and GLA intermediates in bf16, prefetch rows, and simplify attention V reads

The residual stream between row-wise phases is now kept in a bf16 workspace buffer instead of fp32, and is written back as fp32 only in the final phase. The GLA intra-chunk and inter-chunk outputs are also stored as bf16, and the row-wise and gate phases prefetch the next row's loads. Attention gets a new V-transpose layout that allows a single 16-byte LDS read, uses permlane32_swap for the half-wave reductions, and raises wave priority around the QK MFMAs. Smaller tweaks include a reciprocal-based silu and a wider unroll in the modulation GEMV. Storing the residual in bf16 between sub-layers adds rounding error that accumulates across layers.

```diff
diff --git a/kernel.hip b/kernel.hip
--- a/kernel.hip
+++ b/kernel.hip
@@ -74,7 +74,9 @@
     for (int o = 32; o > 0; o >>= 1) v += __shfl_xor(v, o);
     return v;
 }
-DI float silu_f(float v) { return v / (1.f + __expf(-v)); }
+DI float xmax32(float v) { const auto r = __builtin_amdgcn_permlane32_swap(__float_as_uint(v), __float_as_uint(v), false, false); return fmaxf(__uint_as_float(r[0]), __uint_as_float(r[1])); }
+DI float xsum32(float v) { const auto r = __builtin_amdgcn_permlane32_swap(__float_as_uint(v), __float_as_uint(v), false, false); return __uint_as_float(r[0]) + __uint_as_float(r[1]); }
+DI float silu_f(float v) { return v * __builtin_amdgcn_rcpf(1.f + __expf(-v)); }
 DI int crow(int reg, int hf) { return (reg & 3) + 8 * (reg >> 2) + 4 * hf; }
 DI int lthread() { int t = threadIdx.x; asm volatile("" : "+v"(t)); return t; }
 DI int lblock() { int t = blockIdx.x; asm volatile("" : "+s"(t)); return t; }
@@ -301,7 +303,7 @@
         const int j = tid & 63, kg = tid >> 6;
         float a0 = 0.f, a1 = 0.f, a2 = 0.f, a3 = 0.f, a4 = 0.f, a5 = 0.f, a6 = 0.f, a7 = 0.f;
         const float* wp = W + (size_t)(kg * 128) * N + cc + j;
-#pragma unroll 4
+#pragma unroll 16
         for (int k = 0; k < 128; ++k) { const float w = wp[(size_t)k * N]; const int kk = kg * 128 + k;
             a0 += cact[kk] * w; a1 += cact[1024 + kk] * w; a2 += cact[2048 + kk] * w; a3 += cact[3072 + kk] * w;
             a4 += cact[4096 + kk] * w; a5 += cact[5120 + kk] * w; a6 += cact[6144 + kk] * w; a7 += cact[7168 + kk] * w; }
@@ -327,22 +329,38 @@
 }
 
 struct RowP {
-    const float* xin; const bf16_t* y; float* xout; float rw; const float* gate; int gate_bs; const float* g_post;
+    const float* xin_f; const bf16_t* xin_b; const bf16_t* y; float* xout_f; bf16_t* xout_b; float rw; const float* gate; int gate_bs; const float* g_post;
     const float* g1; const float* sh1; const float* sc1; int bs1; bf16_t* h1;
     const float* g2; const float* sh2; const float* sc2; int bs2; bf16_t* h2;
 };
 DI void rowwise_phase(const RowP& a) {
     const int tidx_ = lthread(); const int lane = tidx_ & 63, gw = lblock() * 8 + (tidx_ >> 6), nw = gridDim.x * 8;
+    u32x2 xr[4], yr[4];
+#pragma unroll
+    for (int i = 0; i < 4; ++i) { xr[i] = (u32x2){0u, 0u}; yr[i] = (u32x2){0u, 0u}; }
+#define ROW_LOAD(row_, xd, yd) do { \
+        if (!a.xin_f) { _Pragma("unroll") for (int i = 0; i < 4; ++i) xd[i] = *(const u32x2*)(a.xin_b + (size_t)(row_) * D + i * 256 + lane * 4); } \
+        if (a.y) { _Pragma("unroll") for (int i = 0; i < 4; ++i) yd[i] = *(const u32x2*)(a.y + (size_t)(row_) * D + i * 256 + lane * 4); } } while (0)
+    if (gw < T) ROW_LOAD(gw, xr, yr);
     for (int row = gw; row < T; row += nw) {
         const int b = row >> 12;
+        u32x2 xn[4], yn[4];
+#pragma unroll
+        for (int i = 0; i < 4; ++i) { xn[i] = (u32x2){0u, 0u}; yn[i] = (u32x2){0u, 0u}; }
+        if (row + nw < T) ROW_LOAD(row + nw, xn, yn);
         f32x4 xv[4];
-#pragma unroll
-        for (int i = 0; i < 4; ++i) xv[i] = *(const f32x4*)(a.xin + (size_t)row * D + i * 256 + lane * 4);
+        if (a.xin_f) {
+#pragma unroll
+            for (int i = 0; i < 4; ++i) xv[i] = *(const f32x4*)(a.xin_f + (size_t)row * D + i * 256 + lane * 4);
+        } else {
+#pragma unroll
+            for (int i = 0; i < 4; ++i) { xv[i][0] = lo_f(xr[i][0]); xv[i][1] = hi_f(xr[i][0]); xv[i][2] = lo_f(xr[i][1]); xv[i][3] = hi_f(xr[i][1]); }
+        }
         if (a.y) {
             f32x4 yv[4]; float ss = 0.f;
 #pragma unroll
-            for (int i = 0; i < 4; ++i) { const u32x2 yr = *(const u32x2*)(a.y + (size_t)row * D + i * 256 + lane * 4);
-                yv[i][0] = lo_f(yr[0]); yv[i][1] = hi_f(yr[0]); yv[i][2] = lo_f(yr[1]); yv[i][3] = hi_f(yr[1]);
+            for (int i = 0; i < 4; ++i) {
+                yv[i][0] = lo_f(yr[i][0]); yv[i][1] = hi_f(yr[i][0]); yv[i][2] = lo_f(yr[i][1]); yv[i][3] = hi_f(yr[i][1]);
                 ss += yv[i][0] * yv[i][0] + yv[i][1] * yv[i][1] + yv[i][2] * yv[i][2] + yv[i][3] * yv[i][3]; }
             ss = wave_sum(ss);
             const float rstd = rsqrtf(ss * (1.f / D) + EPS) * a.rw;
@@ -350,7 +368,8 @@
             for (int i = 0; i < 4; ++i) { const int col = i * 256 + lane * 4;
                 const f32x4 gt = *(const f32x4*)(a.gate + (size_t)b * a.gate_bs + col), gp = *(const f32x4*)(a.g_post + col);
                 xv[i] = xv[i] + gt * (yv[i] * rstd) * gp;
-                *(f32x4*)(a.xout + (size_t)row * D + col) = xv[i]; }
+                if (a.xout_f) *(f32x4*)(a.xout_f + (size_t)row * D + col) = xv[i];
+                else { u32x2 pk; pk[0] = pk2(xv[i][0], xv[i][1]); pk[1] = pk2(xv[i][2], xv[i][3]); *(u32x2*)(a.xout_b + (size_t)row * D + col) = pk; } }
         }
         if (a.h1) {
             float ss = 0.f;
@@ -373,7 +392,10 @@
                     *(u32x2*)(a.h2 + (size_t)row * D + col) = pk; }
             }
         }
-    }
+#pragma unroll
+        for (int i = 0; i < 4; ++i) { xr[i] = xn[i]; yr[i] = yn[i]; }
+    }
+#undef ROW_LOAD
 }
 
 DI void ckv_phase(const Prm& p) {
@@ -396,7 +418,7 @@
     }
 }
 DI void cq_phase(const Prm& p) {
-    const float* raw = (const float*)(p.ws + OFF_Y); bf16_t* cqn = (bf16_t*)(p.ws + OFF_Y + (size_t)T * 512 * 4);
+    const float* raw = (const float*)(p.ws + OFF_Y); bf16_t* cqn = (bf16_t*)(p.ws + OFF_H);
     const int tidx_ = lthread(); const int lane = tidx_ & 63, gw = lblock() * 8 + (tidx_ >> 6), nw = gridDim.x * 8;
     for (int row = gw; row < T; row += nw) {
         f32x2 v[3]; float ss = 0.f;
@@ -410,18 +432,30 @@
     }
 }
 DI void gla_gate_phase(const Prm& p) {
-    const float* og = (const float*)(p.ws + OFF_Y); const bf16_t* proj = (const bf16_t*)(p.ws + OFF_BIG); bf16_t* hout = (bf16_t*)(p.ws + OFF_H);
-    const float* oint = (const float*)(p.ws + OFF_BIG);
+    const bf16_t* og = (const bf16_t*)(p.ws + OFF_Y); const bf16_t* proj = (const bf16_t*)(p.ws + OFF_BIG); bf16_t* hout = (bf16_t*)(p.ws + OFF_H);
+    const bf16_t* oint = (const bf16_t*)(p.ws + OFF_BIG);
     const int tidx_ = lthread(); const int lane = tidx_ & 63, gw = lblock() * 8 + (tidx_ >> 6), nw = gridDim.x * 8;
+    u32x4 nx[6];
+#pragma unroll
+    for (int i = 0; i < 6; ++i) nx[i] = (u32x4){0u, 0u, 0u, 0u};
+#define GATE_LOAD(row_) do { nx[0] = *(const u32x4*)(og + (size_t)(row_) * D + lane * 16); nx[1] = *(const u32x4*)(og + (size_t)(row_) * D + lane * 16 + 8); \
+        nx[2] = *(const u32x4*)(oint + (size_t)(row_) * 3328 + lane * 16); nx[3] = *(const u32x4*)(oint + (size_t)(row_) * 3328 + lane * 16 + 8); \
+        nx[4] = *(const u32x4*)(proj + (size_t)(row_) * 3328 + 2048 + lane * 16); nx[5] = *(const u32x4*)(proj + (size_t)(row_) * 3328 + 2048 + lane * 16 + 8); } while (0)
+    if (gw < T) GATE_LOAD(gw);
     for (int row = gw; row < T; row += nw) {
         f32x4 v[4]; float ss = 0.f;
-#pragma unroll
-        for (int i = 0; i < 4; ++i) { v[i] = *(const f32x4*)(og + (size_t)row * D + lane * 16 + i * 4) + *(const f32x4*)(oint + (size_t)row * 1664 + lane * 16 + i * 4);
+        const u32x4 og0 = nx[0], og1 = nx[1], oi0 = nx[2], oi1 = nx[3], r0 = nx[4], r1 = nx[5];
+        if (row + nw < T) GATE_LOAD(row + nw);
+#pragma unroll
+        for (int i = 0; i < 4; ++i) { const unsigned ga = (i < 2) ? og0[2 * i] : og1[2 * (i - 2)], gb = (i < 2) ? og0[2 * i + 1] : og1[2 * (i - 2) + 1];
+            f32x4 oi; oi[0] = lo_f(ga); oi[1] = hi_f(ga); oi[2] = lo_f(gb); oi[3] = hi_f(gb);
+            const unsigned ia = (i < 2) ? oi0[2 * i] : oi1[2 * (i - 2)], ib = (i < 2) ? oi0[2 * i + 1] : oi1[2 * (i - 2) + 1];
+            f32x4 oj; oj[0] = lo_f(ia); oj[1] = hi_f(ia); oj[2] = lo_f(ib); oj[3] = hi_f(ib);
+            v[i] = oi + oj;
             ss += v[i][0] * v[i][0] + v[i][1] * v[i][1] + v[i][2] * v[i][2] + v[i][3] * v[i][3]; }
 #pragma unroll
         for (int o = 8; o > 0; o >>= 1) ss += __shfl_xor(ss, o);
         const float rstd = rsqrtf(ss * (1.f / 256.f) + EPS);
-        const u32x4 r0 = *(const u32x4*)(proj + (size_t)row * 3328 + 2048 + lane * 16), r1 = *(const u32x4*)(proj + (size_t)row * 3328 + 2048 + lane * 16 + 8);
         const int gc = (lane & 15) * 16;
         u32x4 o0, o1;
 #pragma unroll
@@ -434,6 +468,7 @@
         }
         *(u32x4*)(hout + (size_t)row * D + lane * 16) = o0; *(u32x4*)(hout + (size_t)row * D + lane * 16 + 8) = o1;
     }
+#undef GATE_LOAD
 }
 
 DI bf16_t* gla_vt_ptr(unsigned char* ws, int ci) { return (bf16_t*)(ci < 1536 ? ws + OFF_VTA + (size_t)ci * 32768 : ws + OFF_CKVN + (size_t)(ci - 1536) * 32768); }
@@ -448,7 +483,7 @@
     LAS unsigned char* KD = lds + 56832;
     LAS unsigned char* KUT = lds + 74240;
     LAS unsigned char* VTs = lds + 92672;
-    const bf16_t* proj = (const bf16_t*)(p.ws + OFF_BIG); const float* glow = (const float*)(p.ws + OFF_GLOW); float* og = (float*)(p.ws + OFF_Y);
+    const bf16_t* proj = (const bf16_t*)(p.ws + OFF_BIG); const float* glow = (const float*)(p.ws + OFF_GLOW); bf16_t* og = (bf16_t*)(p.ws + OFF_Y);
     bf16_t* QDg = (bf16_t*)(p.ws + OFF_H); bf16_t* KUTg = (bf16_t*)(p.ws + OFF_H + (size_t)2048 * 16384); float* DECg = (float*)(p.ws + OFF_DEC);
     const float qscale = 0.08838834764831845f;
     const int seg = tid >> 7, c = tid & 127;
@@ -562,7 +597,7 @@
                 const bf16x8 bb = *(const LAS bf16x8*)(VTs + dv * 144 + 16 * ((2 * ks + hf) ^ sw));
                 acc0 = MFMA32(a0, bb, acc0); acc1 = MFMA32(a1, bb, acc1); }
 #pragma unroll
-            for (int q = 0; q < 16; ++q) { og[(t0 + crow(q, hf)) * D + h * 256 + dv] = acc0[q]; og[(t0 + 32 + crow(q, hf)) * D + h * 256 + dv] = acc1[q]; }
+            for (int q = 0; q < 16; ++q) { og[(t0 + crow(q, hf)) * D + h * 256 + dv] = f2bf(acc0[q]); og[(t0 + 32 + crow(q, hf)) * D + h * 256 + dv] = f2bf(acc1[q]); }
         }
         __syncthreads();
     }
@@ -571,7 +606,7 @@
 DI void gla_scan_phase(LAS unsigned char* lds, const Prm& p) {
     const int tid = lthread(), wid = __builtin_amdgcn_readfirstlane(tid >> 6), lane = tid & 63, r = lane & 31, hf = lane >> 5;
     constexpr int BUF = 36352;
-    float* oint = (float*)(p.ws + OFF_BIG);
+    bf16_t* oint = (bf16_t*)(p.ws + OFF_BIG);
     const bf16_t* QDg = (const bf16_t*)(p.ws + OFF_H); const bf16_t* KUTg = (const bf16_t*)(p.ws + OFF_H + (size_t)2048 * 16384); const float* DECg = (const float*)(p.ws + OFF_DEC);
     for (int item = lblock(); item < 256; item += gridDim.x) {
         const int bh = item >> 3, sl = item & 7;
@@ -605,7 +640,7 @@
             if (wid == 0) {
             const LAS unsigned char* qb = lds + cur * BUF; const LAS unsigned char* kb = qb + 17408; const LAS float* db = (const LAS float*)(qb + 35840);
             const size_t t0 = (size_t)b * SEQ + (size_t)n * 64;
-            float* op = oint + t0 * 1664 + h * 256 + dv;
+            bf16_t* op = oint + t0 * 3328 + h * 256 + dv;
             f32x16 a0, a1;
 #pragma unroll
             for (int q = 0; q < 16; ++q) { a0[q] = 0.f; a1[q] = 0.f; }
@@ -623,7 +658,7 @@
                     a0 = MFMA32(__builtin_bit_cast(bf16x8, f0), __builtin_bit_cast(bf16x8, sp), a0);
                     a1 = MFMA32(__builtin_bit_cast(bf16x8, f1), __builtin_bit_cast(bf16x8, sp), a1); }
 #pragma unroll
-            for (int q = 0; q < 16; ++q) { op[(size_t)crow(q, hf) * 1664] = a0[q]; op[(size_t)(32 + crow(q, hf)) * 1664] = a1[q]; }
+            for (int q = 0; q < 16; ++q) { op[(size_t)crow(q, hf) * 3328] = f2bf(a0[q]); op[(size_t)(32 + crow(q, hf)) * 3328] = f2bf(a1[q]); }
 #pragma unroll
             for (int t = 0; t < 4; ++t) {
 #pragma unroll
@@ -687,8 +722,9 @@
         u32x4 kraw[3], vraw[2];
         const int kkey = tid >> 4, kc8 = tid & 15;
         const int rkey = tid >> 3, rc8 = tid & 7;
-        const int vp = tid >> 4, vc8 = tid & 15;
-        const int vrd0 = r * VT_STRIDE + 8 * ((hf) ^ (r >> 3)), vrd1 = r * VT_STRIDE + 8 * ((2 + hf) ^ (r >> 3));
+        const int vp = tid & 31, vc8 = tid >> 5;
+        const int vpp = (vp & ~6) | ((vp & 2) << 1) | ((vp & 4) >> 1);
+        const int vrd = r * VT_STRIDE + 16 * hf;
 const unsigned offk0 = (unsigned)(kkey * 2048 + kc8 * 8), offk1 = offk0 + 32u * 2048u, offr = (unsigned)(rkey * 64 + rc8 * 8);
         const unsigned offv0 = (unsigned)(2 * vp * 2048 + 128 + vc8 * 8), offv1 = offv0 + 2048u;
         const bf16_t* kvb0 = KV + tok0 * 2048 + h * 256; const bf16_t* krb0 = KR + tok0 * 64;
@@ -701,8 +737,8 @@
         *(LAS u32x4*)(kt_ + rkey * KT_STRIDE + 256 + rc8 * 16) = kraw[2]; \
         _Pragma("unroll") for (int j2 = 0; j2 < 4; ++j2) { \
             const unsigned lo_ = (vraw[0][j2] & 0xffffu) | (vraw[1][j2] << 16), hi_ = (vraw[0][j2] >> 16) | (vraw[1][j2] & 0xffff0000u); \
-            *(LAS unsigned*)(vt_ + (vc8 * 8 + 2 * j2) * VT_STRIDE + 4 * (vp ^ (2 * vc8))) = lo_; \
-            *(LAS unsigned*)(vt_ + (vc8 * 8 + 2 * j2 + 1) * VT_STRIDE + 4 * (vp ^ (2 * vc8))) = hi_; } } while (0)
+            *(LAS unsigned*)(vt_ + (vc8 * 8 + 2 * j2) * VT_STRIDE + 4 * vpp) = lo_; \
+            *(LAS unsigned*)(vt_ + (vc8 * 8 + 2 * j2 + 1) * VT_STRIDE + 4 * vpp) = hi_; } } while (0)
         ATT_LOAD(0); ATT_STORE(0);
         __syncthreads();
         for (int kt = 0; kt < nkt; ++kt) {
@@ -715,12 +751,14 @@
                 f32x16 s0, s1;
 #pragma unroll
                 for (int q = 0; q < 16; ++q) { s0[q] = 0.f; s1[q] = 0.f; }
+                __builtin_amdgcn_s_setprio(1);
 #pragma unroll
                 for (int ks = 0; ks < 12; ++ks) {
                     const bf16x8 a0 = *(const LAS bf16x8*)(ktb + r * KT_STRIDE + ks * 32 + 16 * hf);
                     const bf16x8 a1 = *(const LAS bf16x8*)(ktb + (32 + r) * KT_STRIDE + ks * 32 + 16 * hf);
                     s0 = MFMA32(a0, qf[ks], s0); s1 = MFMA32(a1, qf[ks], s1);
                     }
+                __builtin_amdgcn_s_setprio(0);
                 const bool diag = (kbase + 63 > q0 + 32 * wid);
                 float mx = -1e30f;
 #pragma unroll
@@ -728,7 +766,7 @@
                     float v0 = s0[q], v1 = s1[q];
                     if (diag) { const int key = kbase + crow(q, hf); if (key > qpos) v0 = -1e30f; if (key + 32 > qpos) v1 = -1e30f; }
                     s0[q] = v0; s1[q] = v1; mx = fmaxf(mx, fmaxf(v0, v1)); }
-                mx = fmaxf(mx, __shfl_xor(mx, 32)) * SC;
+                mx = xmax32(mx) * SC;
                 const float mn = fmaxf(m, mx), alpha = __builtin_amdgcn_exp2f(m - mn);
                 const bool changed = __builtin_amdgcn_ballot_w64(mn > m) != 0ull;
                 m = mn;
@@ -755,11 +793,8 @@
                     for (int ksub = 0; ksub < 2; ++ksub)
 #pragma unroll
                         for (int s = 0; s < 2; ++s) {
-                            const int imm = d * 32 * VT_STRIDE + 32 * (((2 * ksub + s) ^ d) & 3);
-                            const u32x2 lo = *(const LAS u32x2*)(vtb + vrd0 + imm);
-                            const u32x2 hi = *(const LAS u32x2*)(vtb + vrd1 + imm);
-                            u32x4 av; av[0] = lo[0]; av[1] = lo[1]; av[2] = hi[0]; av[3] = hi[1];
-                            O[d] = MFMA32(__builtin_bit_cast(bf16x8, av), pb[ksub][s], O[d]); }
+                            const bf16x8 av = *(const LAS bf16x8*)(vtb + vrd + d * 32 * VT_STRIDE + 32 * (2 * ksub + s));
+                            O[d] = MFMA32(av, pb[ksub][s], O[d]); }
                 }
             }
             if (more) ATT_STORE(cur ^ 1);
@@ -767,7 +802,7 @@
         }
 #undef ATT_LOAD
 #undef ATT_STORE
-        l += __shfl_xor(l, 32);
+        l = xsum32(l);
         const float inv = 1.f / l;
 #pragma unroll
         for (int d = 0; d < 4; ++d)
@@ -873,7 +908,9 @@
         case PH_ROW0: case PH_ROW1: case PH_ROW2: case PH_ROW3: case PH_ROW4: case PH_ROW5: case PH_ROW6: {
             const int ps = (ph == PH_ROW0) ? -1 : (ph == PH_ROW1) ? 0 : (ph == PH_ROW2) ? 1 : (ph == PH_ROW3) ? 2 : (ph == PH_ROW4) ? 3 : (ph == PH_ROW5) ? 4 : 5;
             RowP a;
-            a.xin = (ph <= PH_ROW1) ? p.x : p.out; a.y = nullptr; a.xout = p.out; a.rw = 0.f; a.gate = nullptr; a.gate_bs = 9216; a.g_post = nullptr;
+            bf16_t* XB = (bf16_t*)(ws + OFF_Y + (size_t)T * 1024 * 2);
+            a.xin_f = (ph <= PH_ROW1) ? p.x : nullptr; a.xin_b = XB; a.y = nullptr; a.xout_f = (ph == PH_ROW6) ? p.out : nullptr; a.xout_b = XB;
+            a.rw = 0.f; a.gate = nullptr; a.gate_bs = 9216; a.g_post = nullptr;
             a.g1 = nullptr; a.sh1 = nullptr; a.sc1 = nullptr; a.bs1 = 9216; a.h1 = nullptr; a.g2 = nullptr; a.sh2 = nullptr; a.sc2 = nullptr; a.bs2 = 2048; a.h2 = nullptr;
             if (ps >= 0) { const int l = ps / 3, s = ps % 3; a.y = (const bf16_t*)Y; a.rw = (s == 1) ? 1.f : 0.5f;
                 a.gate = mods + (size_t)l * 8 * 9216 + (3 * s + 2) * 1024; a.g_post = p.norm_g + ((l * 3 + s) * 2 + 1) * 1024; }
@@ -899,7 +936,7 @@
         case PH_GIN: case PH_UQ: case PH_A_G2: case PH_B_G2: case PH_C_G2: case PH_D_G2: case PH_GOUT: case PH_MOUT: {
             pg8::Gemm g; pg8::EpiBf16 E;
             if (ph == PH_GIN) { g = pg8::Gemm{H, (const bf16_t*)(ws + OFF_WGIN), T, 3328, 1024}; E = pg8::EpiBf16{BIG, 3328, (float*)(ws + OFF_GLOW), 12}; }
-            else if (ph == PH_UQ) { g = pg8::Gemm{(const bf16_t*)(ws + OFF_Y + (size_t)T * 512 * 4), (const bf16_t*)(ws + OFF_WUQ), T, 1536, 384}; E = pg8::EpiBf16{(bf16_t*)(ws + OFF_BIG + (size_t)T * 2048 * 2), 1536, nullptr, -1}; }
+            else if (ph == PH_UQ) { g = pg8::Gemm{(const bf16_t*)(ws + OFF_H), (const bf16_t*)(ws + OFF_WUQ), T, 1536, 384}; E = pg8::EpiBf16{(bf16_t*)(ws + OFF_BIG + (size_t)T * 2048 * 2), 1536, nullptr, -1}; }
             else if (ph == PH_GOUT) { g = pg8::Gemm{H, (const bf16_t*)(ws + OFF_WGOUT), T, 1024, 1024}; E = pg8::EpiBf16{(bf16_t*)Y, 1024, nullptr, -1}; }
             else if (ph == PH_MOUT) { g = pg8::Gemm{H, (const bf16_t*)(ws + OFF_WMOUT), T, 1024, 1024}; E = pg8::EpiBf16{(bf16_t*)Y, 1024, nullptr, -1}; }
             else { g = pg8::Gemm{BIG, (const bf16_t*)(ws + OFF_WDN), T, 1024, 2816}; E = pg8::EpiBf16{(bf16_t*)Y, 1024, nullptr, -1}; }
```

After: 4.149 ms. 1.07x faster.
